# Optimization experiments

Measured on AMD Instinct MI355X. Metric: run time of the kernel, lower is better.

Reference implementation:

```python
"""One layer of a conditioned hybrid streaming-encoder trunk (post-norm, DeepNorm scaling).

Inputs:  x (BATCH, SEQ, D_MODEL) float32 residual stream, c (BATCH, D_MODEL) float32 per-sequence
         conditioning vector, plus per-layer parameters stacked on a leading DEPTH axis.
Output:  (BATCH, SEQ, D_MODEL) float32.

Per layer:
  token-mixing sub-layer: h = adaLN(x; c); one combined input projection partitioned into
    [S5 input | diff-attn q | diff-attn k | diff-attn v | gate_ssm | gate_attn];
    branch A = S5 complex-diagonal SSM (associative scan) + GELU/GLU, branch B = chunk-causal
    differential attention (NoPE); each branch projected to D_MODEL, merged by per-channel
    sigmoid gates, one output projection; x <- LN(alpha*x + gate_c * out).
  channel sub-layer: h = adaLN(x; c); convolutional GLU (causal depthwise conv width 3 on the gate
    half before SiLU); x <- LN(alpha*x + gate_c * out).
"""
import math
import jax, jax.numpy as jnp
from jax import lax

D_MODEL = 1024
BATCH = 16
SEQ = 4096
DEPTH = 1

CHUNK = 64
Q_BLOCK = 128
ATT_HEADS = 8
ATT_HEAD_DIM = 64
ATT_V_DIM = 2 * ATT_HEAD_DIM
ATT_QK_WIDTH = 2 * ATT_HEADS * ATT_HEAD_DIM
ATT_V_WIDTH = ATT_HEADS * ATT_V_DIM
SSM_GROUP = 16
SSM_WIDTH = D_MODEL
SSM_GROUPS = SSM_WIDTH // SSM_GROUP
SSM_STATE = 64
DT_MIN = 1e-3
DT_MAX = 1e-1
D_FF = 2816
CONV_W = 3
IN_WIDTH = SSM_WIDTH + 2 * ATT_QK_WIDTH + ATT_V_WIDTH + 2 * D_MODEL
DEEPNORM_ALPHA = (2.0 * DEPTH) ** 0.25
DEEPNORM_BETA = (8.0 * DEPTH) ** -0.25
LN_EPS = 1e-5
RMS_EPS = 1e-5


def _layernorm(x):
    xf = x.astype(jnp.float32)
    mu = jnp.mean(xf, axis=-1, keepdims=True)
    var = jnp.mean(jnp.square(xf - mu), axis=-1, keepdims=True)
    return ((xf - mu) * lax.rsqrt(var + LN_EPS)).astype(x.dtype)


def _cmul(ar, ai, br, bi):
    return ar * br - ai * bi, ar * bi + ai * br


def _s5_branch(u, lam_re, lam_im, log_dt, b_re, b_im, c_re, c_im, d_skip, w_glu, b_glu):
    bsz, seq, _ = u.shape
    ug = u.reshape(bsz, seq, SSM_GROUPS, SSM_GROUP)
    dt = jnp.exp(log_dt)[:, None]
    mag = jnp.exp(lam_re * dt)
    ab_re = mag * jnp.cos(lam_im * dt)
    ab_im = mag * jnp.sin(lam_im * dt)
    den = lam_re * lam_re + lam_im * lam_im
    nr = ab_re - 1.0
    ni = ab_im
    coef_re = (nr * lam_re + ni * lam_im) / den
    coef_im = (ni * lam_re - nr * lam_im) / den
    bb_re, bb_im = _cmul(coef_re[..., None], coef_im[..., None], b_re, b_im)
    bu_re = jnp.einsum('bsgc,gpc->bsgp', ug, bb_re)
    bu_im = jnp.einsum('bsgc,gpc->bsgp', ug, bb_im)
    a_re = jnp.broadcast_to(ab_re, (1, seq) + ab_re.shape)
    a_im = jnp.broadcast_to(ab_im, (1, seq) + ab_im.shape)

    def combine(left, right):
        a1r, a1i, b1r, b1i = left
        a2r, a2i, b2r, b2i = right
        ar, ai = _cmul(a2r, a2i, a1r, a1i)
        br, bi = _cmul(a2r, a2i, b1r, b1i)
        return ar, ai, br + b2r, bi + b2i

    _, _, s_re, s_im = lax.associative_scan(combine, (a_re, a_im, bu_re, bu_im), axis=1)
    y = jnp.einsum('bsgp,gcp->bsgc', s_re, c_re) - jnp.einsum('bsgp,gcp->bsgc', s_im, c_im)
    y = y.reshape(bsz, seq, SSM_WIDTH) + d_skip * u
    z = jax.nn.gelu(y)
    return z * jax.nn.sigmoid(z @ w_glu + b_glu)


def _diff_attention(q, k, v, lam, subln_g, lambda_init):
    bsz, seq = q.shape[0], q.shape[1]
    nb = seq // Q_BLOCK
    k1 = k[:, :, :, 0, :]
    k2 = k[:, :, :, 1, :]
    qb = q.reshape(bsz, nb, Q_BLOCK, ATT_HEADS, 2, ATT_HEAD_DIM).transpose(1, 0, 2, 3, 4, 5)
    key_chunk = jnp.arange(seq) // CHUNK
    scale = ATT_HEAD_DIM ** -0.5

    def block(args):
        qi, i = args
        q_chunk = (i * Q_BLOCK + jnp.arange(Q_BLOCK)) // CHUNK
        mask = key_chunk[None, :] <= q_chunk[:, None]
        s1 = jnp.einsum('bqhd,bkhd->bhqk', qi[:, :, :, 0, :], k1).astype(jnp.float32) * scale
        s2 = jnp.einsum('bqhd,bkhd->bhqk', qi[:, :, :, 1, :], k2).astype(jnp.float32) * scale
        p1 = jax.nn.softmax(jnp.where(mask, s1, -jnp.inf), axis=-1)
        p2 = jax.nn.softmax(jnp.where(mask, s2, -jnp.inf), axis=-1)
        w = (p1 - lam * p2).astype(v.dtype)
        return jnp.einsum('bhqk,bkhe->bqhe', w, v)

    o = lax.map(block, (qb, jnp.arange(nb)))
    o = o.transpose(1, 0, 2, 3, 4).reshape(bsz, seq, ATT_HEADS, ATT_V_DIM)
    of = o.astype(jnp.float32)
    of = of * lax.rsqrt(jnp.mean(of * of, axis=-1, keepdims=True) + RMS_EPS)
    o = (of.astype(o.dtype) * subln_g) * (1.0 - lambda_init)
    return o.reshape(bsz, seq, ATT_V_WIDTH)


def setup_inputs(seed: int = 0) -> dict:
    key = jax.random.key(seed)
    ks = jax.random.split(key, 40)
    f32 = jnp.float32
    L, D, G, P = DEPTH, D_MODEL, SSM_GROUPS, SSM_STATE

    def nrm(k, shape, std):
        return std * jax.random.normal(k, shape, f32)

    n = jnp.arange(P, dtype=f32)
    return {
        "x": nrm(ks[0], (BATCH, SEQ, D), 1.0),
        "c": nrm(ks[1], (BATCH, D), 1.0),
        "w_mod": nrm(ks[2], (L, D, 6 * D), 0.5 * D ** -0.5),
        "b_mod": nrm(ks[3], (L, 6 * D), 0.02),
        "w_in": nrm(ks[4], (L, D, IN_WIDTH), D ** -0.5),
        "ssm_lambda_re": -0.5 + nrm(ks[5], (L, G, P), 0.01),
        "ssm_lambda_im": math.pi * n + nrm(ks[6], (L, G, P), 0.01),
        "ssm_log_dt": jax.random.uniform(ks[7], (L, G), f32, math.log(DT_MIN), math.log(DT_MAX)),
        "ssm_b_re": nrm(ks[8], (L, G, P, SSM_GROUP), (2.0 * SSM_GROUP) ** -0.5),
        "ssm_b_im": nrm(ks[9], (L, G, P, SSM_GROUP), (2.0 * SSM_GROUP) ** -0.5),
        "ssm_c_re": nrm(ks[10], (L, G, SSM_GROUP, P), (2.0 * P) ** -0.5),
        "ssm_c_im": nrm(ks[11], (L, G, SSM_GROUP, P), (2.0 * P) ** -0.5),
        "ssm_d": nrm(ks[12], (L, SSM_WIDTH), 1.0),
        "ssm_w_glu": nrm(ks[13], (L, SSM_WIDTH, SSM_WIDTH), SSM_WIDTH ** -0.5),
        "ssm_b_glu": nrm(ks[14], (L, SSM_WIDTH), 0.02),
        "att_lambda_q1": nrm(ks[15], (L, ATT_HEAD_DIM), 0.1),
        "att_lambda_k1": nrm(ks[16], (L, ATT_HEAD_DIM), 0.1),
        "att_lambda_q2": nrm(ks[17], (L, ATT_HEAD_DIM), 0.1),
        "att_lambda_k2": nrm(ks[18], (L, ATT_HEAD_DIM), 0.1),
        "att_subln_g": 1.0 + nrm(ks[19], (L, ATT_V_DIM), 0.02),
        "w_branch_ssm": nrm(ks[20], (L, SSM_WIDTH, D), SSM_WIDTH ** -0.5),
        "w_branch_att": nrm(ks[21], (L, ATT_V_WIDTH, D), ATT_V_WIDTH ** -0.5),
        "w_out": nrm(ks[22], (L, D, D), DEEPNORM_BETA * D ** -0.5),
        "ln1_g": 1.0 + nrm(ks[23], (L, D), 0.02),
        "ln1_b": nrm(ks[24], (L, D), 0.02),
        "w_up": nrm(ks[25], (L, D, 2 * D_FF), D ** -0.5),
        "conv_w": nrm(ks[26], (L, CONV_W, 1, D_FF), CONV_W ** -0.5),
        "conv_b": nrm(ks[27], (L, D_FF), 0.02),
        "w_down": nrm(ks[28], (L, D_FF, D), DEEPNORM_BETA * D_FF ** -0.5),
        "ln2_g": 1.0 + nrm(ks[29], (L, D), 0.02),
        "ln2_b": nrm(ks[30], (L, D), 0.02),
    }


def reference(x, c, w_mod, b_mod, w_in, ssm_lambda_re, ssm_lambda_im, ssm_log_dt, ssm_b_re, ssm_b_im,
              ssm_c_re, ssm_c_im, ssm_d, ssm_w_glu, ssm_b_glu, att_lambda_q1, att_lambda_k1,
              att_lambda_q2, att_lambda_k2, att_subln_g, w_branch_ssm, w_branch_att, w_out,
              ln1_g, ln1_b, w_up, conv_w, conv_b, w_down, ln2_g, ln2_b):
    bsz, seq, _ = x.shape
    cond = jax.nn.silu(c)
    splits = [SSM_WIDTH, SSM_WIDTH + ATT_QK_WIDTH, SSM_WIDTH + 2 * ATT_QK_WIDTH,
              SSM_WIDTH + 2 * ATT_QK_WIDTH + ATT_V_WIDTH,
              SSM_WIDTH + 2 * ATT_QK_WIDTH + ATT_V_WIDTH + D_MODEL]
    for l in range(DEPTH):
        lambda_init = 0.8 - 0.6 * math.exp(-0.3 * l)
        mod = (cond @ w_mod[l] + b_mod[l])[:, None, :]
        sh1, sc1, g1, sh2, sc2, g2 = jnp.split(mod, 6, axis=-1)

        h = _layernorm(x) * (1.0 + sc1) + sh1
        proj = h @ w_in[l]
        u, q, k, v, gs, ga = jnp.split(proj, splits, axis=-1)
        y_ssm = _s5_branch(u, ssm_lambda_re[l], ssm_lambda_im[l], ssm_log_dt[l], ssm_b_re[l],
                           ssm_b_im[l], ssm_c_re[l], ssm_c_im[l], ssm_d[l], ssm_w_glu[l], ssm_b_glu[l])
        lq1 = att_lambda_q1[l].astype(jnp.float32)
        lk1 = att_lambda_k1[l].astype(jnp.float32)
        lq2 = att_lambda_q2[l].astype(jnp.float32)
        lk2 = att_lambda_k2[l].astype(jnp.float32)
        lam = jnp.exp(jnp.sum(lq1 * lk1)) - jnp.exp(jnp.sum(lq2 * lk2)) + lambda_init
        y_att = _diff_attention(q.reshape(bsz, seq, ATT_HEADS, 2, ATT_HEAD_DIM),
                                k.reshape(bsz, seq, ATT_HEADS, 2, ATT_HEAD_DIM),
                                v.reshape(bsz, seq, ATT_HEADS, ATT_V_DIM),
                                lam, att_subln_g[l], lambda_init)
        merged = (jax.nn.sigmoid(gs) * (y_ssm @ w_branch_ssm[l])
                  + jax.nn.sigmoid(ga) * (y_att @ w_branch_att[l]))
        out = merged @ w_out[l]
        x = _layernorm(DEEPNORM_ALPHA * x + g1 * out) * ln1_g[l] + ln1_b[l]

        h2 = _layernorm(x) * (1.0 + sc2) + sh2
        a, val = jnp.split(h2 @ w_up[l], 2, axis=-1)
        a = lax.conv_general_dilated(a, conv_w[l], window_strides=(1,), padding=[(CONV_W - 1, 0)],
                                     dimension_numbers=('NWC', 'WIO', 'NWC'),
                                     feature_group_count=D_FF) + conv_b[l]
        f = (jax.nn.silu(a) * val) @ w_down[l]
        x = _layernorm(DEEPNORM_ALPHA * x + g2 * f) * ln2_g[l] + ln2_b[l]
    return x
```

## Files before the change

kernel.hip:

```cpp
#include <hip/hip_runtime.h>
#include <hip/hip_cooperative_groups.h>
#include <cstdio>
#include <cstdint>
namespace cg = cooperative_groups;
namespace pg8 {
#define PG8_LAS __attribute__((address_space(3)))
typedef unsigned short bf16_t;
typedef short bf16x8 __attribute__((ext_vector_type(8)));
typedef float f32x4 __attribute__((ext_vector_type(4)));
typedef unsigned u32x4 __attribute__((ext_vector_type(4)));
constexpr int BM = 256, BK = 64, HALF = 128, HTB = HALF * BK * 2  , STAGE_BYTES = 8 * HTB, NXCD = 8, WGM = 8;

__host__ __device__ __forceinline__ int lds_byte(int r, int c) { const int st = (r >> 4) * 2 + (c >> 5), rr = r & 15, cc = c & 31, ob = rr * 64 + cc * 2; return st * 1024 + (ob ^ (((ob >> 9) & 1) << 5)); }
__host__ __device__ __forceinline__ void stage_rc(int b, int& R, int& C) { const int st = b / 1024, sb = b % 1024, swz = sb ^ (((sb >> 9) & 1) << 5); R = (st >> 1) * 16 + swz / 64; C = (st & 1) * 32 + (swz % 64) / 2; }
__host__ __device__ __forceinline__ int perm32(int rho) { const int n = rho >> 4, i = rho & 15; return 8 * (i >> 2) + 4 * n + (i & 3); }

struct Unit { int pm, pn; };
struct Gemm { const bf16_t* A; const bf16_t* Bt; int lda, ldb, K; };

struct StaticOrder {
    int nM, nN, nwg, G, c;
    __host__ __device__ void init(int M, int N, int G_, int c_) { nM = M / BM; nN = N / BM; nwg = nM * nN; G = G_; c = c_; }
    __host__ __device__ bool next(int i, Unit& u) const {
        const long L = (long)i * G + c; if (L >= nwg) return false;
        int wgid = (int)L; { const int q = nwg / NXCD, r = nwg % NXCD, xcd = wgid % NXCD, off = wgid / NXCD; wgid = (xcd < r ? xcd * (q + 1) : r * (q + 1) + (xcd - r) * q) + off; }
        const int nig = WGM * nN, gid = wgid / nig, fm = gid * WGM, gsz = (nM - fm) < WGM ? (nM - fm) : WGM;
        u.pm = fm + ((wgid % nig) % gsz); u.pn = (wgid % nig) / gsz; return true;
    }
    __device__ __forceinline__ void a_ready(const Unit&) const {}
    __device__ __forceinline__ void done(const Unit&) const {}
};

__device__ __forceinline__ unsigned cvt_pk_bf16(float lo, float hi) { unsigned r; asm volatile("v_cvt_pk_bf16_f32 %0, %1, %2" : "=v"(r) : "v"(lo), "v"(hi)); return r; }

__device__ __forceinline__ float bf_lo(unsigned u) { return __uint_as_float(u << 16); }
__device__ __forceinline__ float bf_hi(unsigned u) { return __uint_as_float(u & 0xffff0000u); }
__device__ __forceinline__ float sigmoidf_fast(float x) { return __builtin_amdgcn_rcpf(1.0f + __expf(-x)); }
__device__ __forceinline__ void unpack8(const u32x4 w, float (&f)[8]) { f[0] = bf_lo(w.x); f[1] = bf_hi(w.x); f[2] = bf_lo(w.y); f[3] = bf_hi(w.y); f[4] = bf_lo(w.z); f[5] = bf_hi(w.z); f[6] = bf_lo(w.w); f[7] = bf_hi(w.w); }
enum { EP_PROJ = 0, EP_GLU = 1, EP_BS = 2, EP_BA = 3, EP_OUT = 4, EP_UP = 5, EP_DOWN = 6, EP_UPC = 7 };
template <int MODE> struct Epi {
    static constexpr bool PERM = (MODE != EP_OUT && MODE != EP_DOWN), AFTER_DRAIN = false;
    bf16_t* O; int ldo;
    const bf16_t* X1; int ldx1;
    const bf16_t* X2; int ldx2;
    const float* bias;
    float* F; const float* R; const float* gate; float alpha;
    float qscale;
    bf16_t* S0; bf16_t* S1; bf16_t* S2; const float* cw; const float* cb;
    __device__ __forceinline__ void operator()(const f32x4 (&acc)[2][2][4][2], const Unit& u, int wr, int wc, int fr, int fq) const {
        if constexpr (MODE == EP_UPC) {
            constexpr int FFc = 2816;
            const int lane_ = (int)(threadIdx.x & 63);
            const int src1 = (lane_ & 48) | ((fr + 15) & 15), src2 = (lane_ & 48) | ((fr + 14) & 15);
            const int row0 = u.pm * BM + wr * 64 + fr, fb0 = u.pn * 128 + wc * 16 + 4 * fq;
            f32x4 w0v[2], w1v[2], w2v[2], cbv[2];
#pragma unroll
            for (int bj = 0; bj < 2; ++bj) { w0v[bj] = *(const f32x4*)(cw + fb0 + bj * 64); w1v[bj] = *(const f32x4*)(cw + FFc + fb0 + bj * 64); w2v[bj] = *(const f32x4*)(cw + 2 * FFc + fb0 + bj * 64); cbv[bj] = *(const f32x4*)(cb + fb0 + bj * 64); }
#pragma unroll
            for (int ai = 0; ai < 2; ++ai)
#pragma unroll
                for (int m = 0; m < 4; ++m) {
                    const int row = row0 + ai * HALF + m * 16; const int strip = row >> 6;
#pragma unroll
                    for (int bj = 0; bj < 2; ++bj) {
                        const int fb = fb0 + bj * 64;
                        const f32x4 A = acc[ai][bj][m][0], V = acc[ai][bj][m][1];
                        const f32x4 Ap = acc[ai][bj][m > 0 ? m - 1 : 0][0];
                        float g[4];
#pragma unroll
                        for (int i = 0; i < 4; ++i) {
                            const float c1 = __shfl(A[i], src1), c2 = __shfl(A[i], src2);
                            float p1 = c1, p2 = c2;
                            if (m > 0) { const float d1 = __shfl(Ap[i], src1), d2 = __shfl(Ap[i], src2); p1 = (fr >= 1) ? c1 : d1; p2 = (fr >= 2) ? c2 : d2; }
                            const float cv = w0v[bj][i] * p2 + w1v[bj][i] * p1 + w2v[bj][i] * A[i] + cbv[bj][i];
                            g[i] = cv * sigmoidf_fast(cv) * V[i];
                        }
                        typedef unsigned u32x2 __attribute__((ext_vector_type(2)));
                        if (m == 0 && fr < 2) {
                            u32x2 wa; wa.x = cvt_pk_bf16(A[0], A[1]); wa.y = cvt_pk_bf16(A[2], A[3]);
                            u32x2 wv; wv.x = cvt_pk_bf16(V[0], V[1]); wv.y = cvt_pk_bf16(V[2], V[3]);
                            *(u32x2*)(S0 + ((size_t)strip * 2 + fr) * FFc + fb) = wa; *(u32x2*)(S1 + ((size_t)strip * 2 + fr) * FFc + fb) = wv;
                        } else {
                            u32x2 wg; wg.x = cvt_pk_bf16(g[0], g[1]); wg.y = cvt_pk_bf16(g[2], g[3]);
                            *(u32x2*)(O + (size_t)row * ldo + fb) = wg;
                        }
                        if (m == 3 && fr >= 14) { u32x2 wa; wa.x = cvt_pk_bf16(A[0], A[1]); wa.y = cvt_pk_bf16(A[2], A[3]); *(u32x2*)(S2 + ((size_t)strip * 2 + (fr - 14)) * FFc + fb) = wa; }
                    }
                    asm volatile("" ::: "memory");
                }
        } else
        if constexpr (PERM) {
            const int row0 = u.pm * BM + wr * 64 + fr, col0 = u.pn * BM + wc * 32 + 8 * fq;
            float sc = 1.f; if (MODE == EP_PROJ) { const int colt = u.pn * BM; if (colt >= 1024 && colt < 2048) sc = qscale; }
            float bv[2][8];
            if (MODE == EP_GLU) {
#pragma unroll
                for (int bj = 0; bj < 2; ++bj) { const f32x4 b0 = *(const f32x4*)(bias + col0 + bj * HALF), b1 = *(const f32x4*)(bias + col0 + bj * HALF + 4);
                    bv[bj][0] = b0[0]; bv[bj][1] = b0[1]; bv[bj][2] = b0[2]; bv[bj][3] = b0[3]; bv[bj][4] = b1[0]; bv[bj][5] = b1[1]; bv[bj][6] = b1[2]; bv[bj][7] = b1[3]; }
            }
#pragma unroll
            for (int ai = 0; ai < 2; ++ai)
#pragma unroll
                for (int m = 0; m < 4; ++m) {
                    const size_t row = (size_t)(row0 + ai * HALF + m * 16);
#pragma unroll
                    for (int bj = 0; bj < 2; ++bj) {
                        const int col = col0 + bj * HALF;
                        float v[8];
#pragma unroll
                        for (int j = 0; j < 4; ++j) { v[j] = acc[ai][bj][m][0][j]; v[4 + j] = acc[ai][bj][m][1][j]; }
                        if (MODE == EP_PROJ) {
#pragma unroll
                            for (int j = 0; j < 8; ++j) v[j] *= sc;
                        }
                        if (MODE == EP_GLU) {
                            float z[8]; unpack8(*(const u32x4*)(X1 + row * ldx1 + col), z);
#pragma unroll
                            for (int j = 0; j < 8; ++j) v[j] = z[j] * sigmoidf_fast(v[j] + bv[bj][j]);
                        }
                        if (MODE == EP_BS) {
                            float gt[8]; unpack8(*(const u32x4*)(X1 + row * ldx1 + col), gt);
#pragma unroll
                            for (int j = 0; j < 8; ++j) v[j] = sigmoidf_fast(gt[j]) * v[j];
                        }
                        if (MODE == EP_BA) {
                            float gt[8], m1[8]; unpack8(*(const u32x4*)(X1 + row * ldx1 + col), gt); unpack8(*(const u32x4*)(X2 + row * ldx2 + col), m1);
#pragma unroll
                            for (int j = 0; j < 8; ++j) v[j] = m1[j] + sigmoidf_fast(gt[j]) * v[j];
                        }
                        u32x4 w; w.x = cvt_pk_bf16(v[0], v[1]); w.y = cvt_pk_bf16(v[2], v[3]); w.z = cvt_pk_bf16(v[4], v[5]); w.w = cvt_pk_bf16(v[6], v[7]);
                        *(u32x4*)(O + row * ldo + col) = w;
                    }
                    asm volatile("" ::: "memory");
                }
        } else {
            const int row0 = u.pm * BM + wr * 64 + fr, col0 = u.pn * BM + wc * 32 + 4 * fq;
            const float* gp = gate + (size_t)((u.pm * BM) >> 12) * 6144;
            f32x4 gv[2][2];
#pragma unroll
            for (int bj = 0; bj < 2; ++bj)
#pragma unroll
                for (int n = 0; n < 2; ++n) gv[bj][n] = *(const f32x4*)(gp + col0 + bj * HALF + n * 16);
#pragma unroll
            for (int ai = 0; ai < 2; ++ai)
#pragma unroll
                for (int m = 0; m < 4; ++m) {
                    const size_t off = (size_t)(row0 + ai * HALF + m * 16) * 1024 + col0;
#pragma unroll
                    for (int bj = 0; bj < 2; ++bj)
#pragma unroll
                        for (int n = 0; n < 2; ++n) { const f32x4 rs = *(const f32x4*)(R + off + bj * HALF + n * 16);
                            *(f32x4*)(F + off + bj * HALF + n * 16) = rs * alpha + gv[bj][n] * acc[ai][bj][m][n]; }
                    asm volatile("" ::: "memory");
                }
        }
    }
};

template <class Epi, class Sched, bool ALIGN_EPI = false, bool SP2 = false>
__device__ __forceinline__ void gemm_phase(PG8_LAS unsigned char* lds, const Gemm g, const Sched& S, const Epi& E) {
    int tid_ = threadIdx.x; asm volatile("" : "+v"(tid_)); const int tid = tid_, wid = __builtin_amdgcn_readfirstlane(tid >> 6), lane = tid & 63, wr = wid >> 2, wc = wid & 3, fr = lane & 15, fq = lane >> 4;
    const int K = g.K, nt = K / BK;
    unsigned voffA[2], voffB[2];
#pragma unroll
    for (int i = 0; i < 2; ++i) { int R, C; stage_rc(tid * 16 + i * 8192, R, C); const int Rb = Epi::PERM ? ((R & ~31) + perm32(R & 31)) : R;
        voffA[i] = (unsigned)(R * g.lda + C) * 2u; voffB[i] = (unsigned)(Rb * g.ldb + C) * 2u; }
    const size_t kstep = (size_t)(BK * 2);
    const size_t hstepA = (size_t)HALF * g.lda * 2, hstepB = (size_t)HALF * g.ldb * 2;
    const size_t tstepA = 2 * hstepA, tstepB = 2 * hstepB;
    const unsigned ldsw = (unsigned)wid * 1024u;
    const int aoff = lds_byte(wr * 64 + fr, fq * 8), boff = lds_byte(wc * 32 + fr, fq * 8);
#define PG8_SA(b, h) (((b) * 2 + (h)) * HTB)
#define PG8_SB(b, h) ((4 + (b) * 2 + (h)) * HTB)
#define PG8_STAGE(bufoff, gbase, voff) do { _Pragma("unroll") for (int _i = 0; _i < 2; ++_i) \
        __builtin_amdgcn_global_load_lds((const unsigned*)((const char*)(gbase) + (voff)[_i]), (PG8_LAS unsigned*)(lds + (bufoff) + ldsw + _i * 8192), 16, 0, 0); } while (0)
#define PG8_LDA(dst, b, h) do { _Pragma("unroll") for (int m = 0; m < 4; ++m) _Pragma("unroll") for (int k = 0; k < 2; ++k) dst[m][k] = *(const PG8_LAS bf16x8*)(lds + PG8_SA(b, h) + aoff + m * 2048 + k * 1024); } while (0)
#define PG8_LDB(dst, b, h) do { _Pragma("unroll") for (int n = 0; n < 2; ++n) _Pragma("unroll") for (int k = 0; k < 2; ++k) dst[n][k] = *(const PG8_LAS bf16x8*)(lds + PG8_SB(b, h) + boff + n * 2048 + k * 1024); } while (0)
#define PG8_MMA(ai, bj, At, Bt) do { __builtin_amdgcn_s_setprio(1); _Pragma("unroll") for (int m = 0; m < 4; ++m) _Pragma("unroll") for (int n = 0; n < 2; ++n) _Pragma("unroll") for (int k = 0; k < 2; ++k) \
        acc[ai][bj][m][n] = __builtin_amdgcn_mfma_f32_16x16x32_bf16(Bt[n][k], At[m][k], acc[ai][bj][m][n], 0, 0, 0); __builtin_amdgcn_s_setprio(0); } while (0)
#define PG8_WAIT_V(n) asm volatile("s_waitcnt vmcnt(" #n ")" ::: "memory")
#define PG8_WAIT_L(n) asm volatile("s_waitcnt lgkmcnt(" #n ")" ::: "memory")
#define PG8_BAR __builtin_amdgcn_s_barrier()
#define PG8_SCHED __builtin_amdgcn_sched_barrier(0)
    Unit cur, nxt; int ui = 0;
    if (!S.next(0, cur)) return;
    f32x4 acc[2][2][4][2];
#pragma unroll
    for (int a = 0; a < 2; ++a)
#pragma unroll
        for (int b = 0; b < 2; ++b)
#pragma unroll
            for (int m = 0; m < 4; ++m)
#pragma unroll
                for (int n = 0; n < 2; ++n) acc[a][b][m][n] = (f32x4){0.f, 0.f, 0.f, 0.f};
    bf16x8 At[4][2], B0[2][2], B1[2][2];
    const char* cA = (const char*)g.A + (size_t)cur.pm * tstepA; const char* cB = (const char*)g.Bt + (size_t)cur.pn * tstepB;
    S.a_ready(cur);
    if constexpr (SP2) {
        PG8_STAGE(PG8_SB(0, 0), cB, voffB); PG8_STAGE(PG8_SB(0, 1), cB + hstepB, voffB); PG8_STAGE(PG8_SA(0, 0), cA, voffA); PG8_STAGE(PG8_SA(0, 1), cA + hstepA, voffA);
        if (wr == 1) PG8_BAR;
        PG8_WAIT_V(2); PG8_BAR;
        PG8_STAGE(PG8_SB(1, 0), cB + kstep, voffB); PG8_STAGE(PG8_SA(1, 0), cA + kstep, voffA); PG8_STAGE(PG8_SB(1, 1), cB + hstepB + kstep, voffB);
        PG8_WAIT_V(6); PG8_BAR;
    } else {
        PG8_STAGE(PG8_SB(0, 0), cB, voffB); PG8_STAGE(PG8_SA(0, 0), cA, voffA); PG8_STAGE(PG8_SB(0, 1), cB + hstepB, voffB); PG8_STAGE(PG8_SA(0, 1), cA + hstepA, voffA);
        if (wr == 1) PG8_BAR;
        PG8_WAIT_V(4); PG8_BAR;
        PG8_STAGE(PG8_SB(1, 0), cB + kstep, voffB); PG8_STAGE(PG8_SA(1, 0), cA + kstep, voffA); PG8_STAGE(PG8_SB(1, 1), cB + hstepB + kstep, voffB);
        PG8_WAIT_V(6); PG8_BAR;
    }
    for (;;) {
        const bool has_next = S.next(ui + 1, nxt);
        const char* nA = has_next ? (const char*)g.A + (size_t)nxt.pm * tstepA : cA; const char* nB = has_next ? (const char*)g.Bt + (size_t)nxt.pn * tstepB : cB;
        for (int t = 0; t < nt; t += 2) {
            const bool last = (t == nt - 2);
            const char* a1 = cA + (size_t)(t + 1) * kstep;
            const char* a2 = last ? nA : cA + (size_t)(t + 2) * kstep; const char* b2 = last ? nB : cB + (size_t)(t + 2) * kstep;
            const char* a3 = a2 + kstep; const char* b3 = b2 + kstep;
            if (last && has_next) S.a_ready(nxt);
            if constexpr (SP2) {
            PG8_LDB(B0, 0, 0); PG8_LDB(B1, 0, 1); PG8_SCHED; PG8_LDA(At, 0, 0); PG8_STAGE(PG8_SA(1, 1), a1 + hstepA, voffA);
            PG8_WAIT_V(8); PG8_WAIT_L(0); PG8_BAR; PG8_MMA(0, 0, At, B0); PG8_MMA(0, 1, At, B1); PG8_BAR; PG8_SCHED;
            PG8_LDA(At, 0, 1); PG8_STAGE(PG8_SB(0, 0), b2, voffB); PG8_STAGE(PG8_SB(0, 1), b2 + hstepB, voffB); PG8_STAGE(PG8_SA(0, 0), a2, voffA);
            PG8_WAIT_V(8); PG8_WAIT_L(0); PG8_BAR; PG8_MMA(1, 0, At, B0); PG8_MMA(1, 1, At, B1); PG8_BAR; PG8_SCHED;
            PG8_LDB(B0, 1, 0); PG8_LDB(B1, 1, 1); PG8_SCHED; PG8_LDA(At, 1, 0); PG8_STAGE(PG8_SA(0, 1), a2 + hstepA, voffA);
            PG8_WAIT_V(8); PG8_WAIT_L(0); PG8_BAR; PG8_MMA(0, 0, At, B0); PG8_MMA(0, 1, At, B1); PG8_BAR; PG8_SCHED;
            PG8_LDA(At, 1, 1); PG8_STAGE(PG8_SB(1, 0), b3, voffB); PG8_STAGE(PG8_SB(1, 1), b3 + hstepB, voffB); PG8_STAGE(PG8_SA(1, 0), a3, voffA);
            PG8_WAIT_V(8); PG8_WAIT_L(0); PG8_BAR; PG8_MMA(1, 0, At, B0); PG8_MMA(1, 1, At, B1); PG8_BAR; PG8_SCHED;
            } else {
            PG8_LDB(B0, 0, 0); PG8_SCHED; PG8_LDA(At, 0, 0); PG8_STAGE(PG8_SA(1, 1), a1 + hstepA, voffA);
            PG8_WAIT_L(8); PG8_BAR; PG8_WAIT_L(0); PG8_MMA(0, 0, At, B0); PG8_BAR; PG8_SCHED;
            PG8_LDB(B1, 0, 1); PG8_STAGE(PG8_SB(0, 0), b2, voffB);
            PG8_BAR; PG8_WAIT_L(0); PG8_MMA(0, 1, At, B1); PG8_BAR;
            PG8_LDA(At, 0, 1); PG8_STAGE(PG8_SA(0, 0), a2, voffA);
            PG8_BAR; PG8_WAIT_L(0); PG8_MMA(1, 0, At, B0); PG8_BAR; PG8_SCHED;
            PG8_STAGE(PG8_SB(0, 1), b2 + hstepB, voffB);
            PG8_WAIT_V(6); PG8_BAR; PG8_MMA(1, 1, At, B1); PG8_BAR;
            PG8_LDB(B0, 1, 0); PG8_SCHED; PG8_LDA(At, 1, 0); PG8_STAGE(PG8_SA(0, 1), a2 + hstepA, voffA);
            PG8_WAIT_L(8); PG8_BAR; PG8_WAIT_L(0); PG8_MMA(0, 0, At, B0); PG8_BAR; PG8_SCHED;
            PG8_LDB(B1, 1, 1); PG8_STAGE(PG8_SB(1, 0), b3, voffB);
            PG8_BAR; PG8_WAIT_L(0); PG8_MMA(0, 1, At, B1); PG8_BAR;
            PG8_LDA(At, 1, 1); PG8_STAGE(PG8_SA(1, 0), a3, voffA);
            PG8_BAR; PG8_WAIT_L(0); PG8_MMA(1, 0, At, B0); PG8_BAR; PG8_SCHED;
            PG8_STAGE(PG8_SB(1, 1), b3 + hstepB, voffB);
            PG8_WAIT_V(6); PG8_BAR; PG8_MMA(1, 1, At, B1); PG8_BAR;
            }
        }
        if constexpr (ALIGN_EPI) { if (wr == 0) PG8_BAR; }
        if constexpr (!Epi::AFTER_DRAIN) { E(acc, cur, wr, wc, fr, fq); S.done(cur); }
        if (!has_next) break;
#pragma unroll
        for (int a = 0; a < 2; ++a)
#pragma unroll
            for (int b = 0; b < 2; ++b)
#pragma unroll
                for (int m = 0; m < 4; ++m)
#pragma unroll
                    for (int n = 0; n < 2; ++n) acc[a][b][m][n] = (f32x4){0.f, 0.f, 0.f, 0.f};
        cur = nxt; cA = nA; cB = nB; ++ui;
        if constexpr (ALIGN_EPI) { if (wr == 1) PG8_BAR; }
    }
    PG8_WAIT_V(0);
    if constexpr (!ALIGN_EPI) { if (wr == 0) PG8_BAR; }
    PG8_BAR;
    if constexpr (Epi::AFTER_DRAIN) { E.fused(acc, cur, wr, wc, fr, fq, lds, wid, lane); S.done(cur); }
#undef PG8_SA
#undef PG8_SB
#undef PG8_STAGE
#undef PG8_LDA
#undef PG8_LDB
#undef PG8_MMA
#undef PG8_WAIT_V
#undef PG8_WAIT_L
#undef PG8_BAR
#undef PG8_SCHED
}
}

#include <hip/hip_bf16.h>
#include <cmath>
namespace attn_body {
using bf16=__hip_bfloat16;
using bf16x8=__attribute__((ext_vector_type(8)))short;
using s16x4=__attribute__((ext_vector_type(4)))short;
using f32x16=__attribute__((ext_vector_type(16)))float;
using u32x4=__attribute__((ext_vector_type(4)))unsigned;
constexpr int SEQ=4096,D=64,DM=6144,OP=2048;
constexpr int NW=8,QBLK=32,QB=QBLK*NW,KVBLK=64,NQB=SEQ/QB;
constexpr int ATTN_PITCH=DM, ATTN_UNIT_ROWS=QB;
__device__ __forceinline__ int crow(int r,int hi){return (r&3)+8*(r>>2)+4*hi;}
#define SBAR() __builtin_amdgcn_sched_barrier(0)
__device__ __forceinline__ void cmask(f32x16&p0,f32x16&p1,int jb,int qrel,int hi){
  const float NEG=-INFINITY;
  if(jb>(qrel>>6)){
  #pragma unroll
  for(int r=0;r<16;++r){p0[r]=NEG;p1[r]=NEG;}}
}

constexpr int NSLOT=3, SLOTB=8192;
constexpr int LDS_K=0, LDS_V=NSLOT*SLOTB, LDS_WS=2*NSLOT*SLOTB, LDS_OST=LDS_WS+NW*64*4, LDS_BYTES=LDS_OST+NW*4096;
constexpr float C2=0.125f*1.4426950408889634f;
__device__ __forceinline__ void glds16(const void*gsrc,unsigned lds_dst){unsigned keep;
  asm volatile("s_mov_b32 %0, m0\n\ts_mov_b32 m0, %2\n\ts_nop 0\n\tglobal_load_lds_dwordx4 %1, off\n\ts_mov_b32 m0, %0":"=&s"(keep):"v"(gsrc),"s"(lds_dst):"memory");}
__device__ __forceinline__ float max3f(float a,float b,float c){float r;asm("v_max3_f32 %0, %1, %2, %3":"=v"(r):"v"(a),"v"(b),"v"(c));return r;}
__device__ __forceinline__ float max2f(float a,float b){float r;asm("v_max_f32_e32 %0, %1, %2":"=v"(r):"v"(a),"v"(b));return r;}
__device__ __forceinline__ float fadd_s(float a,float b){float r;asm("v_add_f32_e32 %0, %1, %2":"=v"(r):"v"(a),"v"(b));return r;}
__device__ __forceinline__ float fsub_s(float a,float b){float r;asm("v_sub_f32_e32 %0, %1, %2":"=v"(r):"v"(a),"v"(b));return r;}
typedef float f32x2_t __attribute__((ext_vector_type(2))); typedef __bf16 bf16x2_t __attribute__((ext_vector_type(2)));
__device__ __forceinline__ unsigned cvtpk_s(float lo,float hi){f32x2_t v={lo,hi};bf16x2_t b=__builtin_convertvector(v,bf16x2_t);return __builtin_bit_cast(unsigned,b);}
#define WAIT_BAR(N) asm volatile("s_waitcnt vmcnt(" #N ") lgkmcnt(0)\n\ts_barrier":::"memory")

__device__ __forceinline__ void qkt(f32x16&p0,f32x16&p1,const char*Kslot,const bf16x8*qr,const f32x16&negm,int r32,int hi){
  const char*kb=Kslot+hi*1024+r32*16;
  #pragma unroll
  for(int d0=0;d0<4;++d0){
    const bf16x8 b0=*reinterpret_cast<const bf16x8*>(kb+d0*2048);
    const bf16x8 b1=*reinterpret_cast<const bf16x8*>(kb+d0*2048+512);
    if(d0==0){p0=__builtin_amdgcn_mfma_f32_32x32x16_bf16(b0,qr[0],negm,0,0,0);p1=__builtin_amdgcn_mfma_f32_32x32x16_bf16(b1,qr[0],negm,0,0,0);}
    else{p0=__builtin_amdgcn_mfma_f32_32x32x16_bf16(b0,qr[d0],p0,0,0,0);p1=__builtin_amdgcn_mfma_f32_32x32x16_bf16(b1,qr[d0],p1,0,0,0);}}
}
typedef __attribute__((address_space(3))) const char* lds_cptr;
typedef short v4i16_t __attribute__((ext_vector_type(4)));
__device__ __forceinline__ void kload8(bf16x8*kf,lds_cptr kp){
  kf[0]=*(const __attribute__((address_space(3))) bf16x8*)(kp);      kf[1]=*(const __attribute__((address_space(3))) bf16x8*)(kp+512);
  kf[2]=*(const __attribute__((address_space(3))) bf16x8*)(kp+2048); kf[3]=*(const __attribute__((address_space(3))) bf16x8*)(kp+2560);
  kf[4]=*(const __attribute__((address_space(3))) bf16x8*)(kp+4096); kf[5]=*(const __attribute__((address_space(3))) bf16x8*)(kp+4608);
  kf[6]=*(const __attribute__((address_space(3))) bf16x8*)(kp+6144); kf[7]=*(const __attribute__((address_space(3))) bf16x8*)(kp+6656);
}
__device__ __forceinline__ void kload2(bf16x8*kf,lds_cptr kp,int j){ kf[2*j]=*(const __attribute__((address_space(3))) bf16x8*)(kp+j*2048); kf[2*j+1]=*(const __attribute__((address_space(3))) bf16x8*)(kp+j*2048+512); }
__device__ __forceinline__ s16x4 vtr(lds_cptr p){ return __builtin_bit_cast(s16x4,__builtin_amdgcn_ds_read_tr16_b64_v4i16((__attribute__((address_space(3))) v4i16_t*)p)); }
__device__ __forceinline__ float rowmax(const f32x16&p0,const f32x16&p1){
  float a=max3f(p0[0],p0[1],p1[0]),b=max3f(p0[2],p0[3],p1[1]);a=max3f(a,p1[2],p1[3]);
  #pragma unroll
  for(int r=4;r<16;r+=4){a=max3f(a,p0[r],p0[r+1]);b=max3f(b,p0[r+2],p0[r+3]);a=max3f(a,p1[r],p1[r+1]);b=max3f(b,p1[r+2],p1[r+3]);}
  const float m=max2f(a,b);
  auto rr=__builtin_amdgcn_permlane32_swap(__float_as_uint(m),__float_as_uint(m),false,false);
  return max2f(__uint_as_float(rr[0]),__uint_as_float(rr[1]));
}
__device__ __forceinline__ void pv(f32x16*o,int vb,bf16x8 pa0,bf16x8 pa1,bf16x8 pa2,bf16x8 pa3){
  #pragma unroll
  for(int d0=0;d0<2;++d0){s16x4 lo[4],hi[4];
    #pragma unroll
    for(int ks=0;ks<4;++ks){
      asm volatile("ds_read_b64_tr_b16 %0,%1 offset:%c2":"=&v"(lo[ks]):"v"(vb),"i"(d0*4096+ks*1024):"memory");
      asm volatile("ds_read_b64_tr_b16 %0,%1 offset:%c2":"=&v"(hi[ks]):"v"(vb),"i"(d0*4096+ks*1024+512):"memory");}
    asm volatile("s_waitcnt lgkmcnt(0)":::"memory");SBAR();
    #define PK(k) (bf16x8){lo[k][0],lo[k][1],lo[k][2],lo[k][3],hi[k][0],hi[k][1],hi[k][2],hi[k][3]}
    o[d0]=__builtin_amdgcn_mfma_f32_32x32x16_bf16(pa0,PK(0),o[d0],0,0,0);
    o[d0]=__builtin_amdgcn_mfma_f32_32x32x16_bf16(pa1,PK(1),o[d0],0,0,0);
    o[d0]=__builtin_amdgcn_mfma_f32_32x32x16_bf16(pa2,PK(2),o[d0],0,0,0);
    o[d0]=__builtin_amdgcn_mfma_f32_32x32x16_bf16(pa3,PK(3),o[d0],0,0,0);
    #undef PK
  }
}

#ifndef ATTN_STORE16
#define ATTN_STORE16(p,v) (*(u32x4*)(p)=(v))
#endif
template<int THRL> __device__ __forceinline__ void attn_unit(int b,int h,int hv,int os,int qb,const bf16*Q,const bf16*__restrict__ K,const bf16*__restrict__ V,bf16*O,char*shm){
  int tid_=threadIdx.x; asm volatile("":"+v"(tid_)); const int tid=tid_,lane=tid&63,r32=lane&31,hi=lane>>5; const int wid=__builtin_amdgcn_readfirstlane(tid>>6);
  const long rowbase=(long)b*SEQ; const int q0=qb*QB;
  const bf16*Qw=Q+(rowbase+q0+wid*QBLK)*DM+h*D;
  const bf16*Kh=K+rowbase*DM+h*D,*Vh=V+rowbase*DM+hv*D;
  const unsigned lds0=(unsigned)(uintptr_t)shm;
  float*wsf=(float*)(shm+LDS_WS)+wid*64;
  const bf16*ksrc=Kh+(long)lane*DM+wid*8;
  const bf16*vsrc=Vh+(long)(16*(wid&3)+(lane>>2))*DM+(wid>>2)*32+(lane&3)*8;
  const unsigned kdst=lds0+LDS_K+wid*1024, vdst=lds0+LDS_V+wid*1024;
  #define DMA_K(t,slot) glds16(ksrc+(long)(t)*KVBLK*DM,(unsigned)__builtin_amdgcn_readfirstlane(kdst+(slot)))
  #define DMA_V(t,slot) glds16(vsrc+(long)(t)*KVBLK*DM,(unsigned)__builtin_amdgcn_readfirstlane(vdst+(slot)))
  const int vb0=(int)(lds0+LDS_V)+((lane>>4)&1)*32+(lane&3)*8+(4*hi+((lane&15)>>2))*64;
  const char*Kbase=shm+LDS_K; bf16x8 kf[8];
  const lds_cptr shm3=(lds_cptr)shm; const lds_cptr kp0=shm3+LDS_K+hi*1024+r32*16; const lds_cptr vp0=shm3+LDS_V+((lane>>4)&1)*32+(lane&3)*8+(4*hi+((lane&15)>>2))*64;
  const int NT=(q0+QB)/KVBLK;
  DMA_K(0,0);DMA_V(0,0);DMA_K(1,SLOTB);
  bf16x8 qr[4];
  #pragma unroll
  for(int d0=0;d0<4;++d0)qr[d0]=*reinterpret_cast<const bf16x8*>(&Qw[(long)r32*DM+d0*16+hi*8]);
  float mhat=0.f,l_reg=0.f;f32x16 o[2];o[0]=f32x16{};o[1]=f32x16{};f32x16 negm=f32x16{};asm volatile("":"+v"(negm));
  const int qrel=wid*QBLK+r32;
  #define CMASK(P0,P1,t) do{int jb_=(t)-(NT-4); if(jb_>=0)cmask(P0,P1,jb_,qrel,hi);}while(0)
  bool resc=false;
  #define START(P0,P1) do{ const float rm=rowmax(P0,P1); resc=false; \
    { const float dl=rm; mhat=fadd_s(mhat,dl); \
      _Pragma("unroll") for(int r=0;r<16;++r){P0[r]=fsub_s(P0[r],dl);P1[r]=fsub_s(P1[r],dl);} \
      _Pragma("unroll") for(int r=0;r<16;++r)negm[r]=-mhat; asm volatile("":"+v"(negm)); } \
    _Pragma("unroll") for(int r=0;r<16;++r)P0[r]=__builtin_amdgcn_exp2f(P0[r]); }while(0)
  #define RESC() do{ if(resc){ asm volatile("s_waitcnt lgkmcnt(0)":::"memory"); \
      _Pragma("unroll") for(int d_=0;d_<2;++d_) _Pragma("unroll") for(int r=0;r<16;++r)o[d_][r]*=wsf[crow(r,hi)]; } }while(0)
  f32x16 pA0,pA1,pB0,pB1;
  int sl_prev=0,sl_cur=0,sl_next=SLOTB;
  #define ROT() do{sl_prev=sl_cur;sl_cur=sl_next;sl_next=(sl_next==(NSLOT-1)*SLOTB)?0:sl_next+SLOTB;}while(0)
  DMA_K(2,2*SLOTB);
  WAIT_BAR(3);
  qkt(pA0,pA1,Kbase,qr,negm,r32,hi);asm volatile("s_nop 15\n\ts_nop 7":"+v"(pA0),"+v"(pA1));CMASK(pA0,pA1,0);
  START(pA0,pA1);
  _Pragma("unroll") for(int r=0;r<16;++r)pA1[r]=__builtin_amdgcn_exp2f(pA1[r]);
  WAIT_BAR(0);
  DMA_K(3,0);DMA_V(1,SLOTB);
  ROT();
  kload8(kf,kp0+sl_cur);
  WAIT_BAR(2);
  s16x4 vlo[8],vhi[8]; u32x4 pw0,pw1,pw2,pw3;
  #define PKW(P,B) cvtpk_s(P[B],P[B+1])
  #define PAF(k) __builtin_bit_cast(bf16x8,pw##k)
  #define VFR(i) (bf16x8){vlo[i][0],vlo[i][1],vlo[i][2],vlo[i][3],vhi[i][0],vhi[i][1],vhi[i][2],vhi[i][3]}
  #define PIN(x) asm volatile("":"+v"(x))
  #define MX3(a,b,c) __builtin_fmaxf(__builtin_fmaxf((a),(b)),(c))
  #define GAPA(MF,A0,A1,A2,A3,W0,W1,PW) do{ MF; sacc+=A0; sacc+=A1; sacc+=A2; sacc+=A3; PIN(sacc); W0; W1; PIN(PW); SBAR(); }while(0)
  #define EX(v) __builtin_amdgcn_exp2f(v)
  #define GAPB(MF,X,B) do{ MF; X[B]=EX(X[B]); X[B+1]=EX(X[B+1]); X[B+2]=EX(X[B+2]); X[B+3]=EX(X[B+3]); PIN(X); SBAR(); }while(0)
  #define VRD(i) do{ vlo[i]=vtr(vp_+(((i)>>2)*4096+((i)&3)*1024)); vhi[i]=vtr(vp_+(((i)>>2)*4096+((i)&3)*1024+512)); }while(0)
  #define KRD(G,j) do{ if(G){ kload2(kf,kp0+sl_next,j); SBAR(); } }while(0)
  #define STEP(C0,C1,P0,P1,t,GK,GV,GL) do{ SBAR(); \
    const lds_cptr vp_=vp0+sl_prev; \
    VRD(0); SBAR(); float sacc=(P0[0]+P0[1]); \
    GAPA(C0=__builtin_amdgcn_mfma_f32_32x32x16_bf16(kf[0],qr[0],negm,0,0,0), P0[2],P0[3],P0[4],P0[5],     pw0[0]=PKW(P0,0), pw0[1]=PKW(P0,2), pw0); \
    VRD(4); SBAR(); GAPA(C1=__builtin_amdgcn_mfma_f32_32x32x16_bf16(kf[1],qr[0],negm,0,0,0), P0[6],P0[7],P0[8],P0[9],     pw0[2]=PKW(P0,4), pw0[3]=PKW(P0,6), pw0); \
    VRD(1); SBAR(); GAPA(C0=__builtin_amdgcn_mfma_f32_32x32x16_bf16(kf[2],qr[1],C0,0,0,0),   P0[10],P0[11],P0[12],P0[13], pw1[0]=PKW(P0,8), pw1[1]=PKW(P0,10), pw1); \
    VRD(5); SBAR(); GAPA(C1=__builtin_amdgcn_mfma_f32_32x32x16_bf16(kf[3],qr[1],C1,0,0,0),   P0[14],P0[15],P1[0],P1[1],   pw1[2]=PKW(P0,12),pw1[3]=PKW(P0,14), pw1); \
    VRD(2); SBAR(); GAPA(C0=__builtin_amdgcn_mfma_f32_32x32x16_bf16(kf[4],qr[2],C0,0,0,0),   P1[2],P1[3],P1[4],P1[5],     pw2[0]=PKW(P1,0), pw2[1]=PKW(P1,2), pw2); \
    VRD(6); SBAR(); GAPA(C1=__builtin_amdgcn_mfma_f32_32x32x16_bf16(kf[5],qr[2],C1,0,0,0),   P1[6],P1[7],P1[8],P1[9],     pw2[2]=PKW(P1,4), pw2[3]=PKW(P1,6), pw2); \
    VRD(3); SBAR(); GAPA(C0=__builtin_amdgcn_mfma_f32_32x32x16_bf16(kf[6],qr[3],C0,0,0,0),   P1[10],P1[11],P1[12],P1[13], pw3[0]=PKW(P1,8), pw3[1]=PKW(P1,10), pw3); \
    VRD(7); SBAR(); GAPA(C1=__builtin_amdgcn_mfma_f32_32x32x16_bf16(kf[7],qr[3],C1,0,0,0),   P1[14],P1[15],0.f,0.f,       pw3[2]=PKW(P1,12),pw3[3]=PKW(P1,14), pw3); \
    l_reg+=sacc; \
    if(GK){DMA_K((t)+3,sl_cur);} if(GV){DMA_V((t)+1,sl_next);} \
    CMASK(C0,C1,t); \
    { float a=MX3(C0[0],C0[1],C1[0]),b=MX3(C0[2],C0[3],C1[1]); a=MX3(a,C1[2],C1[3]); \
      _Pragma("unroll") for(int r=4;r<16;r+=4){a=MX3(a,C0[r],C0[r+1]);b=MX3(b,C0[r+2],C0[r+3]);a=MX3(a,C1[r],C1[r+1]);b=MX3(b,C1[r+2],C1[r+3]);} \
      float rm=__builtin_fmaxf(a,b); { auto rr=__builtin_amdgcn_permlane32_swap(__float_as_uint(rm),__float_as_uint(rm),false,false); rm=__builtin_fmaxf(__uint_as_float(rr[0]),__uint_as_float(rr[1])); } \
      resc=false; \
      if(__builtin_expect(__any(rm>(float)THRL),0)){ const float dl=__builtin_fmaxf(rm,0.f); mhat+=dl; \
        _Pragma("unroll") for(int r=0;r<16;++r){C0[r]-=dl;C1[r]-=dl;} \
        _Pragma("unroll") for(int r=0;r<16;++r)negm[r]=-mhat; asm volatile("":"+v"(negm)); \
        const float f=__builtin_amdgcn_exp2f(-dl); l_reg*=f; if(hi==0)wsf[r32]=f; resc=true; } } \
    SBAR(); \
    GAPB(o[0]=__builtin_amdgcn_mfma_f32_32x32x16_bf16(PAF(0),VFR(0),o[0],0,0,0), C0,0); \
    GAPB(o[1]=__builtin_amdgcn_mfma_f32_32x32x16_bf16(PAF(0),VFR(4),o[1],0,0,0), C0,4); \
    KRD(GL,0); GAPB(o[0]=__builtin_amdgcn_mfma_f32_32x32x16_bf16(PAF(1),VFR(1),o[0],0,0,0), C0,8); \
    KRD(GL,1); GAPB(o[1]=__builtin_amdgcn_mfma_f32_32x32x16_bf16(PAF(1),VFR(5),o[1],0,0,0), C0,12); \
    KRD(GL,2); GAPB(o[0]=__builtin_amdgcn_mfma_f32_32x32x16_bf16(PAF(2),VFR(2),o[0],0,0,0), C1,0); \
    KRD(GL,3); GAPB(o[1]=__builtin_amdgcn_mfma_f32_32x32x16_bf16(PAF(2),VFR(6),o[1],0,0,0), C1,4); \
    GAPB(o[0]=__builtin_amdgcn_mfma_f32_32x32x16_bf16(PAF(3),VFR(3),o[0],0,0,0), C1,8); \
    GAPB(o[1]=__builtin_amdgcn_mfma_f32_32x32x16_bf16(PAF(3),VFR(7),o[1],0,0,0), C1,12); \
    }while(0)
  int t=1;
  #undef CMASK
  #define CMASK(P0,P1,t) do{}while(0)
  for(;t+5<NT;t+=2){
    STEP(pB0,pB1,pA0,pA1,t,true,true,true);     WAIT_BAR(2); RESC(); ROT();
    STEP(pA0,pA1,pB0,pB1,t+1,true,true,true);   WAIT_BAR(2); RESC(); ROT();
  }
  #undef CMASK
  #define CMASK(P0,P1,t) do{int jb_=(t)-(NT-4); if(jb_>=0)cmask(P0,P1,jb_,qrel,hi);}while(0)
  #define ENDW(tt) do{ if((tt)+3<NT){WAIT_BAR(2);} else if((tt)+2<NT){WAIT_BAR(1);} else {WAIT_BAR(0);} }while(0)
  for(;t+1<NT;t+=2){
    STEP(pB0,pB1,pA0,pA1,t,(t+3<NT),(t+1<NT),(t+1<NT));       ENDW(t);   RESC(); ROT();
    STEP(pA0,pA1,pB0,pB1,t+1,(t+4<NT),(t+2<NT),(t+2<NT));     ENDW(t+1); RESC(); ROT();
  }
  STEP(pB0,pB1,pA0,pA1,NT-1,false,false,false); RESC();
  { float sacc=pB0[0]+pB0[1]; _Pragma("unroll") for(int r=2;r<16;++r)sacc+=pB0[r]; _Pragma("unroll") for(int r=0;r<16;++r)sacc+=pB1[r]; l_reg+=sacc;
    pw0=(u32x4){PKW(pB0,0),PKW(pB0,2),PKW(pB0,4),PKW(pB0,6)};pw1=(u32x4){PKW(pB0,8),PKW(pB0,10),PKW(pB0,12),PKW(pB0,14)};pw2=(u32x4){PKW(pB1,0),PKW(pB1,2),PKW(pB1,4),PKW(pB1,6)};pw3=(u32x4){PKW(pB1,8),PKW(pB1,10),PKW(pB1,12),PKW(pB1,14)};
    SBAR(); pv(o,vb0+sl_cur,PAF(0),PAF(1),PAF(2),PAF(3)); }
  #undef PKW
  #undef PAF
  #undef VFR
  #undef PIN
  #undef MX3
  #undef GAPA
  #undef GAPB
  #undef EX
  #undef VRD
  #undef KRD
  #undef STEP
  #undef ENDW
  {auto rr=__builtin_amdgcn_permlane32_swap(__float_as_uint(l_reg),__float_as_uint(l_reg),false,false);l_reg=__uint_as_float(rr[0])+__uint_as_float(rr[1]);}
  if(hi==0)wsf[32+r32]=l_reg;asm volatile("s_waitcnt lgkmcnt(0)":::"memory");
  float rli[16];
  #pragma unroll
  for(int r=0;r<16;++r)rli[r]=__builtin_amdgcn_rcpf(wsf[32+crow(r,hi)]);
  bf16*Ow=O+(rowbase+q0+wid*QBLK)*OP+os*D;
  { bf16*stg=(bf16*)(shm+LDS_OST)+wid*2048;
    #pragma unroll
    for(int r=0;r<16;++r){const int orow=crow(r,hi);
      #pragma unroll
      for(int d0=0;d0<2;++d0)stg[orow*64+d0*32+r32]=__float2bfloat16(o[d0][r]*rli[r]);}
    asm volatile("s_waitcnt lgkmcnt(0)":::"memory");
    #pragma unroll
    for(int i=0;i<4;++i){const int row=i*8+(lane>>3),ch=lane&7; const u32x4 v=*(const u32x4*)(stg+row*64+ch*8); ATTN_STORE16(Ow+(long)row*OP+ch*8,v);} }
  asm volatile("s_waitcnt lgkmcnt(0)\n\ts_barrier":::"memory");
  #undef DMA_K
  #undef DMA_V
  #undef CMASK
  #undef START
  #undef RESC
  #undef ROT
}
constexpr int ATTN_LDS_BYTES=LDS_BYTES;
#undef SBAR
#undef WAIT_BAR
}


constexpr int NB = 16, T = 4096, D = 1024, M = NB * T, INW = 6144, FF = 2816, NG = 64, NP = 64;
constexpr float LN_EPS = 1e-5f, RMS_EPS = 1e-5f;
constexpr float DN_ALPHA = 1.189207115002721f;
constexpr float LAMBDA_INIT = 0.2f;
constexpr int NWAVES = 8, NTHREADS = 512;
constexpr size_t MiB = 1u << 20;
constexpr size_t WS_MODP = 0;
constexpr size_t WS_MOD = 6 * MiB;
constexpr size_t WS_WIN = 8 * MiB, WS_WGLU = 20 * MiB, WS_WBS = 22 * MiB, WS_WBA = 24 * MiB, WS_WOUT = 26 * MiB, WS_WUP = 28 * MiB, WS_WDOWN = 40 * MiB;
constexpr size_t WS_PROJ = 64 * MiB;
constexpr size_t WS_HB = 832 * MiB;
constexpr size_t WS_END = 960 * MiB;
constexpr int LDS_BYTES = 147456;
constexpr size_t WS_CTL = 7 * MiB, CTL_ZERO_BYTES = 64 * 1024;
constexpr int CW_BAR = 1024, CW_QUEUE = 8192;
constexpr int LDSCTL_OFF = 131072, MISC_OFF = LDSCTL_OFF + 320;

#define GAS __attribute__((address_space(1)))
#define LAS __attribute__((address_space(3)))
typedef unsigned short bf16;
typedef unsigned v4u __attribute__((ext_vector_type(4)));
typedef unsigned v2u __attribute__((ext_vector_type(2)));
typedef float f32x4 __attribute__((ext_vector_type(4)));
typedef float f32x16 __attribute__((ext_vector_type(16)));
typedef short bf16x8 __attribute__((ext_vector_type(8)));
#define LDS_WAIT() asm volatile("s_waitcnt lgkmcnt(0)" ::: "memory")
__device__ __forceinline__ unsigned f2bf(float f) { unsigned u = __builtin_bit_cast(unsigned, f); return (u + 0x7fffu + ((u >> 16) & 1u)) >> 16; }
typedef float f32x2_t __attribute__((ext_vector_type(2))); typedef __bf16 bf16x2_t __attribute__((ext_vector_type(2)));
__device__ __forceinline__ unsigned pk2(float lo, float hi) { f32x2_t v = {lo, hi}; bf16x2_t b = __builtin_convertvector(v, bf16x2_t); return __builtin_bit_cast(unsigned, b); }
__device__ __forceinline__ float bfl(unsigned u) { return __uint_as_float(u << 16); }
__device__ __forceinline__ float bfh(unsigned u) { return __uint_as_float(u & 0xffff0000u); }
__device__ __forceinline__ float wave_sum(float v) {
#pragma unroll
    for (int o = 1; o < 64; o <<= 1) v += __shfl_xor(v, o);
    return v;
}
__device__ __forceinline__ float sigm(float x) { return 1.0f / (1.0f + __expf(-x)); }

struct Args { const float* in[31]; float* out; unsigned char* ws; };
typedef const Args __attribute__((address_space(4)))* KArgs;
__device__ __forceinline__ KArgs kargs() { unsigned long long p = (unsigned long long)__builtin_amdgcn_kernarg_segment_ptr(); asm volatile("" : "+s"(p)); return (KArgs)p; }

typedef GAS unsigned gu32;
#define XB_TMO      128
#define XB_XCNT(j)  (256  + 64 * (j))
#define XB_XSUB(j)  (1280 + 64 * (j))
#define XB_XGEN(j)  (2304 + 64 * (j))
#define XB_TOP      3328
#define XB_TOPGEN   3392
#define XCD_BAR_WORDS 3456
#define XB_SPIN_CAP (1u << 18)

__device__ __forceinline__ unsigned xb_ld(unsigned* p)              { return __hip_atomic_load(p, __ATOMIC_RELAXED, __HIP_MEMORY_SCOPE_AGENT); }
__device__ __forceinline__ unsigned xb_add(unsigned* p, unsigned v) { return __hip_atomic_fetch_add(p, v, __ATOMIC_RELAXED, __HIP_MEMORY_SCOPE_AGENT); }
__device__ __forceinline__ unsigned xb_xcc_id() { return (unsigned)__builtin_amdgcn_s_getreg((3 << 11) | 20) & 0xFu; }
#define XB_SPIN(cond, bar) do { unsigned _sp = 0; while (cond) { __builtin_amdgcn_s_sleep(1); \
    if ((++_sp & 255u) == 0u) { if (xb_ld(&(bar)[XB_TMO])) break; if (_sp > XB_SPIN_CAP) { atomicAdd(&(bar)[XB_TMO], 1u); break; } } } } while (0)

struct XcdBarrier {
    unsigned* bar; unsigned x;
    volatile LAS unsigned* st;
};

__device__ __forceinline__ XcdBarrier xcd_barrier_post(unsigned* bar, volatile LAS unsigned* st) {
    XcdBarrier b; b.bar = bar; b.x = xb_xcc_id(); b.st = st;
    if (threadIdx.x == 0) (void)xb_add(&bar[XB_XCNT(b.x)], 1u);
    return b;
}
__device__ __forceinline__ void xcd_barrier_complete(unsigned* bar, unsigned x, unsigned& nloc, unsigned& nx) {
    const unsigned G = gridDim.x * gridDim.y * gridDim.z;
    unsigned sum, cnt, mine, sp = 0u;
    for (;;) {
        sum = 0u; cnt = 0u; mine = 0u;
#pragma unroll
        for (unsigned j = 0; j < 16; ++j) { const unsigned c = xb_ld(&bar[XB_XCNT(j)]); sum += c; cnt += (c > 0u) ? 1u : 0u; mine = (j == x) ? c : mine; }
        if (sum == G) break;
        __builtin_amdgcn_s_sleep(1);
        if ((++sp & 255u) == 0u) { if (xb_ld(&bar[XB_TMO])) break; if (sp > XB_SPIN_CAP) { atomicAdd(&bar[XB_TMO], 1u); break; } }
    }
    nloc = mine > 0u ? mine : 1u; nx = cnt > 0u ? cnt : 1u;
}

__device__ __forceinline__ void xcd_barrier(const XcdBarrier& b) {
    asm volatile("s_waitcnt vmcnt(0)" ::: "memory");
    __syncthreads();
    if (threadIdx.x == 0) {
        unsigned* bar = b.bar;
        __builtin_amdgcn_s_waitcnt(0);
        unsigned nloc = b.st[0], nx = b.st[1];
        if (nloc == 0u) { xcd_barrier_complete(bar, b.x, nloc, nx); b.st[0] = nloc; b.st[1] = nx; }
        const unsigned old = xb_add(&bar[XB_XSUB(b.x)], 1u);
        const unsigned gen = old / nloc;
        if (old + 1u == (gen + 1u) * nloc) {
            __builtin_amdgcn_fence(__ATOMIC_RELEASE, "agent");
            asm volatile("s_waitcnt vmcnt(0)" ::: "memory");
            const unsigned og = xb_add(&bar[XB_TOP], 1u);
            const unsigned tg = og / nx;
            if (og + 1u == (tg + 1u) * nx) xb_add(&bar[XB_TOPGEN], 1u);
            else XB_SPIN(xb_ld(&bar[XB_TOPGEN]) == tg, bar);
            __builtin_amdgcn_fence(__ATOMIC_ACQUIRE, "agent");
            xb_add(&bar[XB_XGEN(b.x)], 1u);
            asm volatile("s_waitcnt vmcnt(0)" ::: "memory");
        } else {
            XB_SPIN(xb_ld(&bar[XB_XGEN(b.x)]) == gen, bar);
            __builtin_amdgcn_fence(__ATOMIC_ACQUIRE, "agent");
            asm volatile("s_waitcnt vmcnt(0)" ::: "memory");
        }
    }
    __syncthreads();
}


template <bool UPPERM = false> __device__ __forceinline__ void p0_transpose_item(const float* W, int K, int N, bf16* WT, LAS float* scr, int item, int lane) {
    const int nblk = N / 32, kb = item / nblk, nb = item % nblk, k0 = 64 * kb, n0 = 32 * nb;
#pragma unroll 8
    for (int i = 0; i < 32; ++i) { const int kk = 2 * i + (lane >> 5); scr[kk * 33 + (lane & 31)] = W[(size_t)(k0 + kk) * N + n0 + (lane & 31)]; }
    LDS_WAIT(); asm volatile("" ::: "memory");
    const int c = lane & 7;
#pragma unroll
    for (int j = 0; j < 4; ++j) { const int n = (lane >> 3) + 8 * j; const LAS float* s = scr + (8 * c) * 33 + n;
        v4u o; o.x = pk2(s[0 * 33], s[1 * 33]); o.y = pk2(s[2 * 33], s[3 * 33]); o.z = pk2(s[4 * 33], s[5 * 33]); o.w = pk2(s[6 * 33], s[7 * 33]);
        int dr = n0 + n; if (UPPERM) { const int f = dr >= FF ? dr - FF : dr; dr = 8 * (f >> 2) + (dr >= FF ? 4 : 0) + (f & 3); }
        *(v4u*)(WT + (size_t)dr * K + k0 + 8 * c) = o; }
    LDS_WAIT(); asm volatile("" ::: "memory");
}

__device__ __forceinline__ void p0_mod_item(const float* c, const float* w_mod, const float* b_mod, float* part, int item, int lane) {
    const int cgp = item % 96, ks = item / 96, col = cgp * 64 + lane;
    float acc[16];
#pragma unroll
    for (int b = 0; b < 16; ++b) acc[b] = 0.f;
    for (int kk = 0; kk < 64; ++kk) {
        const int k = ks * 64 + kk;
        const float w = w_mod[(size_t)k * INW + col];
#pragma unroll
        for (int b = 0; b < 16; ++b) { const float cv = c[b * D + k]; acc[b] += (cv * sigm(cv)) * w; }
    }
    const float bm = (ks == 0) ? b_mod[col] : 0.f;
#pragma unroll
    for (int b = 0; b < 16; ++b) part[((size_t)ks * 16 + b) * INW + col] = acc[b] + bm;
}


__device__ __forceinline__ void ldrow(const float* p, int lane, f32x4 (&v)[4]) { const f32x4* xr = (const f32x4*)p + lane;
#pragma unroll
    for (int j = 0; j < 4; ++j) v[j] = xr[64 * j]; }
__device__ __forceinline__ void row_stats2(const f32x4 (&a)[4], const f32x4 (&b)[4], float& ma, float& ra, float& mb, float& rb) {
    float sa = 0.f, qa = 0.f, sb = 0.f, qb = 0.f;
#pragma unroll
    for (int j = 0; j < 4; ++j) { sa += (a[j].x + a[j].y) + (a[j].z + a[j].w); qa += (a[j].x * a[j].x + a[j].y * a[j].y) + (a[j].z * a[j].z + a[j].w * a[j].w);
                                  sb += (b[j].x + b[j].y) + (b[j].z + b[j].w); qb += (b[j].x * b[j].x + b[j].y * b[j].y) + (b[j].z * b[j].z + b[j].w * b[j].w); }
#pragma unroll
    for (int o = 1; o < 64; o <<= 1) { sa += __shfl_xor(sa, o); qa += __shfl_xor(qa, o); sb += __shfl_xor(sb, o); qb += __shfl_xor(qb, o); }
    ma = sa * (1.f / D); mb = sb * (1.f / D);
    ra = 1.f / sqrtf(fmaxf(qa * (1.f / D) - ma * ma, 0.f) + LN_EPS); rb = 1.f / sqrtf(fmaxf(qb * (1.f / D) - mb * mb, 0.f) + LN_EPS);
}
__device__ __forceinline__ void st_bf16row(bf16* orow, int lane, const f32x4 (&y)[4]) { v2u* o8 = (v2u*)orow + lane;
#pragma unroll
    for (int j = 0; j < 4; ++j) { v2u w; w.x = pk2(y[j].x, y[j].y); w.y = pk2(y[j].z, y[j].w); o8[64 * j] = w; } }
template <int MODE> __device__ __forceinline__ void ln_pass(const float* src, float* dstf, bf16* dsth, const float* g, const float* bta, const float* mod, int sh_off, int sc_off, int gw, int NGW, int lane) {
    f32x4 ca[4], cb[4], na[4], nb[4];
    int m = gw;
    if (m < M) { ldrow(src + (size_t)m * D, lane, ca); ldrow(src + (size_t)(m + NGW) * D, lane, cb); }
    for (; m < M; m += 2 * NGW) {
        const int mn = m + 2 * NGW;
        if (mn < M) { ldrow(src + (size_t)mn * D, lane, na); ldrow(src + (size_t)(mn + NGW) * D, lane, nb); }
        float ma, ra, mb, rb; row_stats2(ca, cb, ma, ra, mb, rb);
        if (MODE == 0) {
            const float* moda = mod + (size_t)(m >> 12) * INW; const float* modb = mod + (size_t)((m + NGW) >> 12) * INW;
#pragma unroll
            for (int j = 0; j < 4; ++j) { const f32x4 sca = ((const f32x4*)(moda + sc_off))[lane + 64 * j], sha = ((const f32x4*)(moda + sh_off))[lane + 64 * j];
                                          const f32x4 scb = ((const f32x4*)(modb + sc_off))[lane + 64 * j], shb = ((const f32x4*)(modb + sh_off))[lane + 64 * j];
                ca[j] = (ca[j] - ma) * ra * (sca + 1.0f) + sha; cb[j] = (cb[j] - mb) * rb * (scb + 1.0f) + shb; }
            st_bf16row(dsth + (size_t)m * D, lane, ca); st_bf16row(dsth + (size_t)(m + NGW) * D, lane, cb);
        } else {
#pragma unroll
            for (int j = 0; j < 4; ++j) { const f32x4 gg = ((const f32x4*)g)[lane + 64 * j], bb = ((const f32x4*)bta)[lane + 64 * j];
                ca[j] = (ca[j] - ma) * ra * gg + bb; cb[j] = (cb[j] - mb) * rb * gg + bb;
                ((f32x4*)(dstf + (size_t)m * D))[lane + 64 * j] = ca[j]; ((f32x4*)(dstf + (size_t)(m + NGW) * D))[lane + 64 * j] = cb[j]; }
            if (MODE == 1) {
                row_stats2(ca, cb, ma, ra, mb, rb);
                const float* moda = mod + (size_t)(m >> 12) * INW; const float* modb = mod + (size_t)((m + NGW) >> 12) * INW;
#pragma unroll
                for (int j = 0; j < 4; ++j) { const f32x4 sca = ((const f32x4*)(moda + sc_off))[lane + 64 * j], sha = ((const f32x4*)(moda + sh_off))[lane + 64 * j];
                                              const f32x4 scb = ((const f32x4*)(modb + sc_off))[lane + 64 * j], shb = ((const f32x4*)(modb + sh_off))[lane + 64 * j];
                    ca[j] = (ca[j] - ma) * ra * (sca + 1.0f) + sha; cb[j] = (cb[j] - mb) * rb * (scb + 1.0f) + shb; }
                st_bf16row(dsth + (size_t)m * D, lane, ca); st_bf16row(dsth + (size_t)(m + NGW) * D, lane, cb);
            }
        }
#pragma unroll
        for (int j = 0; j < 4; ++j) { ca[j] = na[j]; cb[j] = nb[j]; }
    }
}

__device__ __forceinline__ float gelu_tanh(float x) {
    const float u = 0.7978845608028654f * (x + 0.044715f * x * x * x);
    return x * __builtin_amdgcn_rcpf(1.0f + __expf(-2.0f * u));
}
__device__ __forceinline__ bf16x8 pack8(const float (&f)[8]) {
    v4u w; w.x = pk2(f[0], f[1]); w.y = pk2(f[2], f[3]); w.z = pk2(f[4], f[5]); w.w = pk2(f[6], f[7]); return __builtin_bit_cast(bf16x8, w);
}

__device__ __forceinline__ void ssm_item(KArgs a, int g, int bp, LAS unsigned char* wl, int lane) {
    const float* lam_re = a->in[5]; const float* lam_im = a->in[6]; const float* log_dt = a->in[7];
    const float* b_re = a->in[8]; const float* b_im = a->in[9]; const float* c_re = a->in[10]; const float* c_im = a->in[11]; const float* dsk = a->in[12];
    const bf16* proj = (const bf16*)(a->ws + WS_PROJ); bf16* zb = (bf16*)(a->ws + WS_HB);
    const int r = lane & 31, h = lane >> 5;
    const float dt = expf(log_dt[g]);
    float are[2], aim[2];
    bf16x8 bfr[4];
#pragma unroll
    for (int i = 0; i < 2; ++i) {
        const int p = r + 32 * i; const float lr = lam_re[g * NP + p], li = lam_im[g * NP + p];
        const float mag = expf(lr * dt), ar = mag * cosf(li * dt), ai = mag * sinf(li * dt);
        const float den = lr * lr + li * li, nr = ar - 1.0f, ni = ai;
        const float cr = (nr * lr + ni * li) / den, ci = (ni * lr - nr * li) / den;
        are[i] = ar; aim[i] = ai;
        const float* br = b_re + ((size_t)(g * NP + p)) * 16 + 8 * h; const float* bi = b_im + ((size_t)(g * NP + p)) * 16 + 8 * h;
        float fre[8], fim[8];
#pragma unroll
        for (int j = 0; j < 8; ++j) { fre[j] = cr * br[j] - ci * bi[j]; fim[j] = cr * bi[j] + ci * br[j]; }
        bfr[i] = pack8(fre); bfr[2 + i] = pack8(fim);
    }
    const int cch = lane & 15, kg = lane >> 4;
    bf16x8 cfr[4], dfr;
#pragma unroll
    for (int s = 0; s < 4; ++s) {
        const int p0 = 8 * s + 2 * kg; const float* cr = c_re + ((size_t)(g * 16 + cch)) * NP; const float* ci = c_im + ((size_t)(g * 16 + cch)) * NP;
        float f[8] = {cr[p0], -ci[p0], cr[p0 + 32], -ci[p0 + 32], cr[p0 + 1], -ci[p0 + 1], cr[p0 + 33], -ci[p0 + 33]};
        cfr[s] = pack8(f);
    }
    { float f[8];
#pragma unroll
      for (int j = 0; j < 8; ++j) f[j] = (kg < 2 && (8 * kg + j) == cch) ? dsk[g * 16 + cch] : 0.f;
      dfr = pack8(f); }
    const int b0 = 2 * bp;
    const int beta_r = (r >> 2) & 1, tok_r = 4 * (r >> 3) + (r & 3);
    const bf16* ua = proj + ((size_t)(b0 + beta_r) * T + tok_r) * INW + g * 16 + 8 * h;
    const bf16* ud = proj + ((size_t)b0 * T + cch) * INW + g * 16 + 8 * (kg & 1);
    bf16* zo = zb + ((size_t)b0 * T + 4 * kg) * D + g * 16 + cch;
    float sr[2] = {0.f, 0.f}, si[2] = {0.f, 0.f};
    LAS unsigned char* wrow = wl + (16 * h) * 272 + 8 * r;
    const LAS unsigned char* rrow = wl + cch * 272 + 16 * kg;
    bf16x8 af = *(const bf16x8*)(ua);
    for (int t0 = 0; t0 < T; t0 += 16) {
        const bf16x8 afc = af;
        if (t0 + 16 < T) af = *(const bf16x8*)(ua + (size_t)(t0 + 16) * INW);
        bf16x8 u0 = {0, 0, 0, 0, 0, 0, 0, 0}, u1 = {0, 0, 0, 0, 0, 0, 0, 0};
        if (kg < 2) { u0 = *(const bf16x8*)(ud + (size_t)t0 * INW); u1 = *(const bf16x8*)(ud + (size_t)(T + t0) * INW); }
        const f32x16 zz = {0.f, 0.f, 0.f, 0.f, 0.f, 0.f, 0.f, 0.f, 0.f, 0.f, 0.f, 0.f, 0.f, 0.f, 0.f, 0.f};
        const f32x16 bre0 = __builtin_amdgcn_mfma_f32_32x32x16_bf16(afc, bfr[0], zz, 0, 0, 0);
        const f32x16 bre1 = __builtin_amdgcn_mfma_f32_32x32x16_bf16(afc, bfr[1], zz, 0, 0, 0);
        const f32x16 bim0 = __builtin_amdgcn_mfma_f32_32x32x16_bf16(afc, bfr[2], zz, 0, 0, 0);
        const f32x16 bim1 = __builtin_amdgcn_mfma_f32_32x32x16_bf16(afc, bfr[3], zz, 0, 0, 0);
#pragma unroll
        for (int t = 0; t < 16; ++t) {
            const float nr0 = are[0] * sr[0] - aim[0] * si[0] + bre0[t], ni0 = are[0] * si[0] + aim[0] * sr[0] + bim0[t];
            const float nr1 = are[1] * sr[1] - aim[1] * si[1] + bre1[t], ni1 = are[1] * si[1] + aim[1] * sr[1] + bim1[t];
            sr[0] = nr0; si[0] = ni0; sr[1] = nr1; si[1] = ni1;
            v2u w; w.x = pk2(nr0, ni0); w.y = pk2(nr1, ni1);
            *(LAS v2u*)(wrow + t * 272) = w;
        }
        LDS_WAIT(); asm volatile("" ::: "memory");
#pragma unroll
        for (int be = 0; be < 2; ++be) {
            f32x4 y = {0.f, 0.f, 0.f, 0.f};
#pragma unroll
            for (int s = 0; s < 4; ++s) { const bf16x8 sa = *(const LAS bf16x8*)(rrow + be * 16 * 272 + 64 * s); y = __builtin_amdgcn_mfma_f32_16x16x32_bf16(sa, cfr[s], y, 0, 0, 0); }
            y = __builtin_amdgcn_mfma_f32_16x16x32_bf16(be ? u1 : u0, dfr, y, 0, 0, 0);
#pragma unroll
            for (int q = 0; q < 4; ++q) zo[((size_t)be * T + t0 + q) * D] = (bf16)pk2(gelu_tanh(y[q]), 0.f);
        }
        LDS_WAIT(); asm volatile("" ::: "memory");
    }
}

struct YRow { v4u a0, a1, b0, b1; };
__device__ __forceinline__ void yatt_load(const bf16* orow, int lane, YRow& r) {
    const int hh = lane >> 3, e0 = (lane & 7) * 16;
    const bf16* p1 = orow + (4 * hh + (e0 >> 6)) * 64 + (e0 & 63);
    r.a0 = *(const v4u*)(p1); r.a1 = *(const v4u*)(p1 + 8); r.b0 = *(const v4u*)(p1 + 128); r.b1 = *(const v4u*)(p1 + 136);
}
__device__ __forceinline__ void yatt_fin(const YRow& r, bf16* yrow, const float (&sg)[16], float lam, int lane) {
    const int hh = lane >> 3, e0 = (lane & 7) * 16;
    float o[16];
#pragma unroll
    for (int i = 0; i < 2; ++i) { const v4u a = i ? r.a1 : r.a0, b = i ? r.b1 : r.b0;
        o[8 * i + 0] = bfl(a.x) - lam * bfl(b.x); o[8 * i + 1] = bfh(a.x) - lam * bfh(b.x); o[8 * i + 2] = bfl(a.y) - lam * bfl(b.y); o[8 * i + 3] = bfh(a.y) - lam * bfh(b.y);
        o[8 * i + 4] = bfl(a.z) - lam * bfl(b.z); o[8 * i + 5] = bfh(a.z) - lam * bfh(b.z); o[8 * i + 6] = bfl(a.w) - lam * bfl(b.w); o[8 * i + 7] = bfh(a.w) - lam * bfh(b.w); }
    float ss = 0.f;
#pragma unroll
    for (int j = 0; j < 16; ++j) ss += o[j] * o[j];
    ss += __shfl_xor(ss, 1); ss += __shfl_xor(ss, 2); ss += __shfl_xor(ss, 4);
    const float rs = 1.f / sqrtf(ss * (1.f / 128.f) + RMS_EPS) * (1.0f - LAMBDA_INIT);
    float y[16];
#pragma unroll
    for (int j = 0; j < 16; ++j) y[j] = o[j] * rs * sg[j];
    v4u w0, w1; w0.x = pk2(y[0], y[1]); w0.y = pk2(y[2], y[3]); w0.z = pk2(y[4], y[5]); w0.w = pk2(y[6], y[7]); w1.x = pk2(y[8], y[9]); w1.y = pk2(y[10], y[11]); w1.z = pk2(y[12], y[13]); w1.w = pk2(y[14], y[15]);
    *(v4u*)(yrow + hh * 128 + e0) = w0; *(v4u*)(yrow + hh * 128 + e0 + 8) = w1;
}
__device__ __forceinline__ void yatt_pass(const bf16* OBp, bf16* PROJp, const float* subg, float lam, int gw, int NGW, int lane) {
    float sg[16];
#pragma unroll
    for (int j = 0; j < 16; ++j) sg[j] = subg[(lane & 7) * 16 + j];
    YRow c0, c1, c2, c3, n0, n1, n2, n3;
    int m = gw;
    if (m < M) { yatt_load(OBp + (size_t)m * 2048, lane, c0); yatt_load(OBp + (size_t)(m + NGW) * 2048, lane, c1); yatt_load(OBp + (size_t)(m + 2 * NGW) * 2048, lane, c2); yatt_load(OBp + (size_t)(m + 3 * NGW) * 2048, lane, c3); }
    for (; m < M; m += 4 * NGW) {
        const int mn = m + 4 * NGW;
        if (mn < M) { yatt_load(OBp + (size_t)mn * 2048, lane, n0); yatt_load(OBp + (size_t)(mn + NGW) * 2048, lane, n1); yatt_load(OBp + (size_t)(mn + 2 * NGW) * 2048, lane, n2); yatt_load(OBp + (size_t)(mn + 3 * NGW) * 2048, lane, n3); }
        yatt_fin(c0, PROJp + (size_t)m * INW + 1024, sg, lam, lane); yatt_fin(c1, PROJp + (size_t)(m + NGW) * INW + 1024, sg, lam, lane);
        yatt_fin(c2, PROJp + (size_t)(m + 2 * NGW) * INW + 1024, sg, lam, lane); yatt_fin(c3, PROJp + (size_t)(m + 3 * NGW) * INW + 1024, sg, lam, lane);
        c0 = n0; c1 = n1; c2 = n2; c3 = n3;
    }
}

__device__ __forceinline__ void up8(const v4u p, float (&f)[8]) { f[0] = bfl(p.x); f[1] = bfh(p.x); f[2] = bfl(p.y); f[3] = bfh(p.y); f[4] = bfl(p.z); f[5] = bfh(p.z); f[6] = bfl(p.w); f[7] = bfh(p.w); }
__device__ __forceinline__ void conv_item(bf16* proj, const float* cw, const float* cb, int item) {
    const int cc = item % (FF / 8), rr = item / (FF / 8), f0 = cc * 8, t0 = rr * 8;
    bf16* base = proj + (size_t)t0 * INW + f0;
    v4u pa[10], pv[8];
    const bool first = (t0 & (T - 1)) == 0;
    const v4u zero4 = {0u, 0u, 0u, 0u};
    pa[0] = first ? zero4 : *(const v4u*)(base - 2 * (size_t)INW); pa[1] = first ? zero4 : *(const v4u*)(base - (size_t)INW);
#pragma unroll
    for (int i = 0; i < 8; ++i) { pa[2 + i] = *(const v4u*)(base + (size_t)i * INW); pv[i] = *(const v4u*)(base + (size_t)i * INW + FF); }
    float w0[8], w1[8], w2[8], bb[8];
#pragma unroll
    for (int j = 0; j < 8; ++j) { w0[j] = cw[f0 + j]; w1[j] = cw[FF + f0 + j]; w2[j] = cw[2 * FF + f0 + j]; bb[j] = cb[f0 + j]; }
    float am2[8], am1[8];
    up8(pa[0], am2); up8(pa[1], am1);
#pragma unroll
    for (int i = 0; i < 8; ++i) {
        float a0[8], vv[8], o[8]; up8(pa[2 + i], a0); up8(pv[i], vv);
#pragma unroll
        for (int j = 0; j < 8; ++j) { const float cv = w0[j] * am2[j] + w1[j] * am1[j] + w2[j] * a0[j] + bb[j]; o[j] = cv * __builtin_amdgcn_rcpf(1.0f + __expf(-cv)) * vv[j]; am2[j] = am1[j]; am1[j] = a0[j]; }
        v4u w; w.x = pk2(o[0], o[1]); w.y = pk2(o[2], o[3]); w.z = pk2(o[4], o[5]); w.w = pk2(o[6], o[7]);
        *(v4u*)(base + (size_t)i * INW + FF) = w;
    }
}

__device__ __forceinline__ void convfix_item(bf16* Gb, const bf16* S0, const bf16* S1, const bf16* S2, const float* cw, const float* cb, int item) {
    const int cc = item % (FF / 8), sj = item / (FF / 8), j = sj & 1, s = sj >> 1, f0 = cc * 8;
    const bool first = (s & 63) == 0;
    const v4u z4 = {0u, 0u, 0u, 0u};
    const v4u l62 = first ? z4 : *(const v4u*)(S2 + ((size_t)(s - 1) * 2 + 0) * FF + f0), l63 = first ? z4 : *(const v4u*)(S2 + ((size_t)(s - 1) * 2 + 1) * FF + f0);
    const v4u a0 = *(const v4u*)(S0 + ((size_t)s * 2 + 0) * FF + f0), a1 = *(const v4u*)(S0 + ((size_t)s * 2 + 1) * FF + f0);
    const v4u vv = *(const v4u*)(S1 + ((size_t)s * 2 + j) * FF + f0);
    float pm2[8], pm1[8], ac[8], vf[8], o[8];
    if (j == 0) { up8(l62, pm2); up8(l63, pm1); up8(a0, ac); } else { up8(l63, pm2); up8(a0, pm1); up8(a1, ac); }
    up8(vv, vf);
#pragma unroll
    for (int q = 0; q < 8; ++q) { const float cv = cw[f0 + q] * pm2[q] + cw[FF + f0 + q] * pm1[q] + cw[2 * FF + f0 + q] * ac[q] + cb[f0 + q]; o[q] = cv * __builtin_amdgcn_rcpf(1.0f + __expf(-cv)) * vf[q]; }
    v4u w; w.x = pk2(o[0], o[1]); w.y = pk2(o[2], o[3]); w.z = pk2(o[4], o[5]); w.w = pk2(o[6], o[7]);
    *(v4u*)(Gb + ((size_t)s * 64 + j) * FF + f0) = w;
}

__global__ void __launch_bounds__(NTHREADS, 2) mk_fwd(Args args) {
    extern __shared__ __attribute__((aligned(16))) unsigned char lds[];
    cg::grid_group grid = cg::this_grid();
    LAS unsigned char* L = (LAS unsigned char*)lds;
    const int tid = threadIdx.x, lane = tid & 63, wave = __builtin_amdgcn_readfirstlane(tid >> 6);
    const int G = gridDim.x, bx = blockIdx.x;
    const int vcu = (G % 8 == 0) ? (bx % 8) * (G / 8) + bx / 8 : bx;
    const int gw = vcu * NWAVES + wave, NGW = G * NWAVES;
    unsigned char* ws = kargs()->ws;
    bf16* WinT = (bf16*)(ws + WS_WIN); bf16* WgluT = (bf16*)(ws + WS_WGLU); bf16* WbsT = (bf16*)(ws + WS_WBS); bf16* WbaT = (bf16*)(ws + WS_WBA);
    bf16* WoutT = (bf16*)(ws + WS_WOUT); bf16* WupT = (bf16*)(ws + WS_WUP); bf16* WdownT = (bf16*)(ws + WS_WDOWN);
    bf16* PROJ = (bf16*)(ws + WS_PROJ); bf16* HB = (bf16*)(ws + WS_HB);
    float* MODP = (float*)(ws + WS_MODP); float* MOD = (float*)(ws + WS_MOD);
    float* OUT = kargs()->out; bf16* OB = (bf16*)kargs()->out;
#define GSYNC_CG() do { __builtin_amdgcn_fence(__ATOMIC_RELEASE, "agent"); grid.sync(); __builtin_amdgcn_fence(__ATOMIC_ACQUIRE, "agent"); } while (0)
#define GSYNC() xcd_barrier(bar)
    for (int u = tid; u < (LDS_BYTES - LDSCTL_OFF) / 4; u += NTHREADS) ((LAS unsigned*)(L + LDSCTL_OFF))[u] = 0u;
    __syncthreads();
    const XcdBarrier bar = xcd_barrier_post((unsigned*)(ws + WS_CTL) + CW_BAR, (volatile LAS unsigned*)(L + MISC_OFF) + 8);

    {
        LAS float* scr = (LAS float*)(L + wave * 16384);
        constexpr int I_IN = (D / 64) * (INW / 32), I_SQ = (D / 64) * (D / 32), I_UP = (D / 64) * (2 * FF / 32), I_DN = (FF / 64) * (D / 32);
        constexpr int NITEMS = I_IN + 4 * I_SQ + I_UP + I_DN;
        for (int it = gw; it < NITEMS; it += NGW) {
            int r = it;
            if (r < I_IN) { p0_transpose_item(kargs()->in[4], D, INW, WinT, scr, r, lane); continue; } r -= I_IN;
            if (r < I_SQ) { p0_transpose_item(kargs()->in[13], D, D, WgluT, scr, r, lane); continue; } r -= I_SQ;
            if (r < I_SQ) { p0_transpose_item(kargs()->in[20], D, D, WbsT, scr, r, lane); continue; } r -= I_SQ;
            if (r < I_SQ) { p0_transpose_item(kargs()->in[21], D, D, WbaT, scr, r, lane); continue; } r -= I_SQ;
            if (r < I_SQ) { p0_transpose_item(kargs()->in[22], D, D, WoutT, scr, r, lane); continue; } r -= I_SQ;
            if (r < I_UP) { p0_transpose_item<true>(kargs()->in[25], D, 2 * FF, WupT, scr, r, lane); continue; } r -= I_UP;
            p0_transpose_item(kargs()->in[28], FF, D, WdownT, scr, r, lane);
        }
        for (int it = gw; it < 96 * 16; it += NGW) p0_mod_item(kargs()->in[1], kargs()->in[2], kargs()->in[3], MODP, it, lane);
    }
    GSYNC_CG();
    for (int i = bx * NTHREADS + tid; i < 16 * INW; i += G * NTHREADS) { float s = 0.f;
#pragma unroll
        for (int ks = 0; ks < 16; ++ks) s += MODP[(size_t)ks * 16 * INW + i];
        MOD[i] = s; }
    GSYNC();
    ln_pass<0>(kargs()->in[0], nullptr, HB, nullptr, nullptr, MOD, 0, D, gw, NGW, lane);
    GSYNC();
    {
        pg8::Gemm g{HB, WinT, D, D, D}; pg8::StaticOrder S; S.init(M, INW, G, bx);
        pg8::Epi<pg8::EP_PROJ> E{}; E.O = PROJ; E.ldo = INW; E.qscale = attn_body::C2;
        pg8::gemm_phase<pg8::Epi<pg8::EP_PROJ>, pg8::StaticOrder, true, true>(L, g, S, E);
    }
    GSYNC();
    {
        if (bx < 64) {
            ssm_item(kargs(), (bx * 8 + wave) >> 3, (bx * 8 + wave) & 7, L + wave * 16384, lane);
            __syncthreads();
        }
        unsigned* qctr = (unsigned*)(ws + WS_CTL) + CW_QUEUE;
        volatile LAS unsigned* qw = (volatile LAS unsigned*)(L + MISC_OFF) + 16;
        const int xcc = (int)(xb_xcc_id() & 7u);
        for (int s = 0; s < 8; ++s) {
            const int xq = (xcc + s) & 7;
            for (;;) {
                if (tid == 0) qw[0] = __hip_atomic_fetch_add(qctr + 64 * xq, 1u, __ATOMIC_RELAXED, __HIP_MEMORY_SCOPE_AGENT);
                __syncthreads();
                const int idx = __builtin_amdgcn_readfirstlane((int)qw[0]);
                __syncthreads();
                if (idx >= 1024) break;
                const int gp = idx >> 6, within = idx & 63, qb = 15 - (within >> 2), sub = within & 3, vh = sub & 1;
                const int gidx = xq + 8 * (2 * gp + (sub >> 1)), b = gidx >> 4, hm = gidx & 15;
                attn_body::attn_unit<8>(b, hm, 2 * (hm >> 1) + vh, 2 * hm + vh, qb, (const attn_body::bf16*)(PROJ + 1024), (const attn_body::bf16*)(PROJ + 2048), (const attn_body::bf16*)(PROJ + 3072), (attn_body::bf16*)OB, (char*)lds);
            }
        }
    }
    GSYNC();
    {
        float lam;
        { const float v1 = kargs()->in[15][lane] * kargs()->in[16][lane], v2 = kargs()->in[17][lane] * kargs()->in[18][lane];
          lam = expf(wave_sum(v1)) - expf(wave_sum(v2)) + LAMBDA_INIT; }
        yatt_pass(OB, PROJ, kargs()->in[19], lam, gw, NGW, lane);
        pg8::Gemm g{HB, WgluT, D, D, D}; pg8::StaticOrder S; S.init(M, D, G, bx);
        pg8::Epi<pg8::EP_GLU> E{}; E.O = PROJ; E.ldo = INW; E.X1 = HB; E.ldx1 = D; E.bias = kargs()->in[14];
        pg8::gemm_phase<pg8::Epi<pg8::EP_GLU>, pg8::StaticOrder, true, true>(L, g, S, E);
    }
    GSYNC();
    {
        pg8::Gemm g{PROJ, WbsT, INW, D, D}; pg8::StaticOrder S; S.init(M, D, G, bx);
        pg8::Epi<pg8::EP_BS> E{}; E.O = PROJ + 2048; E.ldo = INW; E.X1 = PROJ + 4096; E.ldx1 = INW;
        pg8::gemm_phase<pg8::Epi<pg8::EP_BS>, pg8::StaticOrder, true, true>(L, g, S, E);
    }
    {
        pg8::Gemm g{PROJ + 1024, WbaT, INW, D, D}; pg8::StaticOrder S; S.init(M, D, G, bx);
        pg8::Epi<pg8::EP_BA> E{}; E.O = PROJ + 3072; E.ldo = INW; E.X1 = PROJ + 5120; E.ldx1 = INW; E.X2 = PROJ + 2048; E.ldx2 = INW;
        pg8::gemm_phase<pg8::Epi<pg8::EP_BA>, pg8::StaticOrder, true, true>(L, g, S, E);
    }
    GSYNC();
    {
        pg8::Gemm g{PROJ + 3072, WoutT, INW, D, D}; pg8::StaticOrder S; S.init(M, D, G, bx);
        pg8::Epi<pg8::EP_OUT> E{}; E.F = OUT; E.R = kargs()->in[0]; E.gate = MOD + 2 * D; E.alpha = DN_ALPHA;
        pg8::gemm_phase<pg8::Epi<pg8::EP_OUT>, pg8::StaticOrder, true, true>(L, g, S, E);
    }
    GSYNC();
    ln_pass<1>(OUT, OUT, HB, kargs()->in[23], kargs()->in[24], MOD, 3 * D, 4 * D, gw, NGW, lane);
    GSYNC();
    bf16* GB = PROJ; bf16* SB0 = (bf16*)(ws + WS_PROJ + 416 * MiB); bf16* SB1 = (bf16*)(ws + WS_PROJ + 432 * MiB); bf16* SB2 = (bf16*)(ws + WS_PROJ + 448 * MiB);
    {
        pg8::Gemm g{HB, WupT, D, D, D}; pg8::StaticOrder S; S.init(M, 2 * FF, G, bx);
        pg8::Epi<pg8::EP_UPC> E{}; E.O = GB; E.ldo = FF; E.S0 = SB0; E.S1 = SB1; E.S2 = SB2; E.cw = kargs()->in[26]; E.cb = kargs()->in[27];
        pg8::gemm_phase<pg8::Epi<pg8::EP_UPC>, pg8::StaticOrder, true, true>(L, g, S, E);
    }
    GSYNC();
    for (int it = bx * NTHREADS + tid; it < (M / 64) * 2 * (FF / 8); it += G * NTHREADS) convfix_item(GB, SB0, SB1, SB2, kargs()->in[26], kargs()->in[27], it);
    GSYNC();
    {
        pg8::Gemm g{GB, WdownT, FF, FF, FF}; pg8::StaticOrder S; S.init(M, D, G, bx);
        pg8::Epi<pg8::EP_DOWN> E{}; E.F = OUT; E.R = OUT; E.gate = MOD + 5 * D; E.alpha = DN_ALPHA;
        pg8::gemm_phase<pg8::Epi<pg8::EP_DOWN>, pg8::StaticOrder, true, true>(L, g, S, E);
    }
    GSYNC();
    ln_pass<2>(OUT, OUT, nullptr, kargs()->in[29], kargs()->in[30], nullptr, 0, 0, gw, NGW, lane);
}

extern "C" void kernel_launch(void* const* d_in, const int* in_sizes, int n_in, void* d_out, int out_size, void* d_ws, size_t ws_size, hipStream_t stream) {
    static int grid = 0;
    if (grid == 0) {
        if (n_in != 31 || in_sizes[0] != M * D || out_size != M * D || ws_size < WS_END) { fprintf(stderr, "kernel_launch: unexpected shapes (n_in %d, in0 %d, out %d, ws %zu); nothing launched\n", n_in, n_in > 0 ? in_sizes[0] : -1, out_size, ws_size); grid = -1; return; }
        int dev = 0, cus = 0, per_cu = 0;
        if (hipGetDevice(&dev) != hipSuccess || hipDeviceGetAttribute(&cus, hipDeviceAttributeMultiprocessorCount, dev) != hipSuccess) { grid = -1; return; }
        if (hipFuncSetAttribute((const void*)mk_fwd, hipFuncAttributeMaxDynamicSharedMemorySize, LDS_BYTES) != hipSuccess) { fprintf(stderr, "kernel_launch: hipFuncSetAttribute failed\n"); grid = -1; return; }
        if (hipOccupancyMaxActiveBlocksPerMultiprocessor(&per_cu, (const void*)mk_fwd, NTHREADS, LDS_BYTES) != hipSuccess || per_cu < 1) { fprintf(stderr, "kernel_launch: occupancy query says %d\n", per_cu); per_cu = 1; }
        (void)hipGetLastError();
        grid = cus * per_cu;
    }
    if (grid < 0) return;
    if (hipMemsetAsync((char*)d_ws + WS_CTL, 0, CTL_ZERO_BYTES, stream) != hipSuccess) { fprintf(stderr, "kernel_launch: memset failed\n"); return; }
    Args a{};
    for (int i = 0; i < 31; ++i) a.in[i] = (const float*)d_in[i];
    a.out = (float*)d_out; a.ws = (unsigned char*)d_ws;
    void* kargs[] = {&a};
    hipError_t e = hipLaunchCooperativeKernel((const void*)mk_fwd, dim3(grid), dim3(NTHREADS), kargs, LDS_BYTES, stream);
    if (e != hipSuccess) fprintf(stderr, "kernel_launch: cooperative launch failed: %s (grid %d)\n", hipGetErrorString(e), grid);
}
```

Measured before the change: 4.739 ms.

## Compute full 128-wide V head per attention unit, halving QK^T recomputation

Each differential-attention work unit now computes the output for the whole 128-dim V head (four accumulators) instead of a 64-dim half, so the QK^T scores and softmax for a (q-map, head) pair are computed once rather than twice. The V DMA and LDS slots are doubled, wait counts are adjusted, and the work queue shrinks from 1024 to 512 units. The max subtraction moves from the MFMA accumulator seed (negm) to an explicit subtract after QK^T. Separately, opaque-register wrappers are added to lane/tid arguments in several phases. This raises register and LDS pressure per unit and halves the number of units available for load balancing.

```diff
diff --git a/kernel.hip b/kernel.hip
--- a/kernel.hip
+++ b/kernel.hip
@@ -298,7 +298,7 @@
 }
 
 constexpr int NSLOT=3, SLOTB=8192;
-constexpr int LDS_K=0, LDS_V=NSLOT*SLOTB, LDS_WS=2*NSLOT*SLOTB, LDS_OST=LDS_WS+NW*64*4, LDS_BYTES=LDS_OST+NW*4096;
+constexpr int LDS_K=0, LDS_V=NSLOT*SLOTB, LDS_WS=LDS_V+NSLOT*2*SLOTB, LDS_OST=LDS_WS+NW*64*4, LDS_BYTES=LDS_OST+NW*4096;
 constexpr float C2=0.125f*1.4426950408889634f;
 __device__ __forceinline__ void glds16(const void*gsrc,unsigned lds_dst){unsigned keep;
   asm volatile("s_mov_b32 %0, m0\n\ts_mov_b32 m0, %2\n\ts_nop 0\n\tglobal_load_lds_dwordx4 %1, off\n\ts_mov_b32 m0, %0":"=&s"(keep):"v"(gsrc),"s"(lds_dst):"memory");}
@@ -339,7 +339,7 @@
 }
 __device__ __forceinline__ void pv(f32x16*o,int vb,bf16x8 pa0,bf16x8 pa1,bf16x8 pa2,bf16x8 pa3){
   #pragma unroll
-  for(int d0=0;d0<2;++d0){s16x4 lo[4],hi[4];
+  for(int d0=0;d0<4;++d0){s16x4 lo[4],hi[4];
     #pragma unroll
     for(int ks=0;ks<4;++ks){
       asm volatile("ds_read_b64_tr_b16 %0,%1 offset:%c2":"=&v"(lo[ks]):"v"(vb),"i"(d0*4096+ks*1024):"memory");
@@ -368,7 +368,7 @@
   const bf16*vsrc=Vh+(long)(16*(wid&3)+(lane>>2))*DM+(wid>>2)*32+(lane&3)*8;
   const unsigned kdst=lds0+LDS_K+wid*1024, vdst=lds0+LDS_V+wid*1024;
   #define DMA_K(t,slot) glds16(ksrc+(long)(t)*KVBLK*DM,(unsigned)__builtin_amdgcn_readfirstlane(kdst+(slot)))
-  #define DMA_V(t,slot) glds16(vsrc+(long)(t)*KVBLK*DM,(unsigned)__builtin_amdgcn_readfirstlane(vdst+(slot)))
+  #define DMA_V(t,slot) do{ glds16(vsrc+(long)(t)*KVBLK*DM,(unsigned)__builtin_amdgcn_readfirstlane(vdst+2*(slot))); glds16(vsrc+64+(long)(t)*KVBLK*DM,(unsigned)__builtin_amdgcn_readfirstlane(vdst+2*(slot)+8192)); }while(0)
   const int vb0=(int)(lds0+LDS_V)+((lane>>4)&1)*32+(lane&3)*8+(4*hi+((lane&15)>>2))*64;
   const char*Kbase=shm+LDS_K; bf16x8 kf[8];
   const lds_cptr shm3=(lds_cptr)shm; const lds_cptr kp0=shm3+LDS_K+hi*1024+r32*16; const lds_cptr vp0=shm3+LDS_V+((lane>>4)&1)*32+(lane&3)*8+(4*hi+((lane&15)>>2))*64;
@@ -377,22 +377,22 @@
   bf16x8 qr[4];
   #pragma unroll
   for(int d0=0;d0<4;++d0)qr[d0]=*reinterpret_cast<const bf16x8*>(&Qw[(long)r32*DM+d0*16+hi*8]);
-  float mhat=0.f,l_reg=0.f;f32x16 o[2];o[0]=f32x16{};o[1]=f32x16{};f32x16 negm=f32x16{};asm volatile("":"+v"(negm));
+  float mhat=0.f,l_reg=0.f;f32x16 o[4];o[0]=f32x16{};o[1]=f32x16{};o[2]=f32x16{};o[3]=f32x16{};const f32x16 negm=f32x16{};
   const int qrel=wid*QBLK+r32;
   #define CMASK(P0,P1,t) do{int jb_=(t)-(NT-4); if(jb_>=0)cmask(P0,P1,jb_,qrel,hi);}while(0)
   bool resc=false;
   #define START(P0,P1) do{ const float rm=rowmax(P0,P1); resc=false; \
     { const float dl=rm; mhat=fadd_s(mhat,dl); \
       _Pragma("unroll") for(int r=0;r<16;++r){P0[r]=fsub_s(P0[r],dl);P1[r]=fsub_s(P1[r],dl);} \
-      _Pragma("unroll") for(int r=0;r<16;++r)negm[r]=-mhat; asm volatile("":"+v"(negm)); } \
+      } \
     _Pragma("unroll") for(int r=0;r<16;++r)P0[r]=__builtin_amdgcn_exp2f(P0[r]); }while(0)
   #define RESC() do{ if(resc){ asm volatile("s_waitcnt lgkmcnt(0)":::"memory"); \
-      _Pragma("unroll") for(int d_=0;d_<2;++d_) _Pragma("unroll") for(int r=0;r<16;++r)o[d_][r]*=wsf[crow(r,hi)]; } }while(0)
+      _Pragma("unroll") for(int d_=0;d_<4;++d_) _Pragma("unroll") for(int r=0;r<16;++r)o[d_][r]*=wsf[crow(r,hi)]; } }while(0)
   f32x16 pA0,pA1,pB0,pB1;
   int sl_prev=0,sl_cur=0,sl_next=SLOTB;
   #define ROT() do{sl_prev=sl_cur;sl_cur=sl_next;sl_next=(sl_next==(NSLOT-1)*SLOTB)?0:sl_next+SLOTB;}while(0)
   DMA_K(2,2*SLOTB);
-  WAIT_BAR(3);
+  WAIT_BAR(4);
   qkt(pA0,pA1,Kbase,qr,negm,r32,hi);asm volatile("s_nop 15\n\ts_nop 7":"+v"(pA0),"+v"(pA1));CMASK(pA0,pA1,0);
   START(pA0,pA1);
   _Pragma("unroll") for(int r=0;r<16;++r)pA1[r]=__builtin_amdgcn_exp2f(pA1[r]);
@@ -400,7 +400,7 @@
   DMA_K(3,0);DMA_V(1,SLOTB);
   ROT();
   kload8(kf,kp0+sl_cur);
-  WAIT_BAR(2);
+  WAIT_BAR(3);
   s16x4 vlo[8],vhi[8]; u32x4 pw0,pw1,pw2,pw3;
   #define PKW(P,B) cvtpk_s(P[B],P[B+1])
   #define PAF(k) __builtin_bit_cast(bf16x8,pw##k)
@@ -410,10 +410,12 @@
   #define GAPA(MF,A0,A1,A2,A3,W0,W1,PW) do{ MF; sacc+=A0; sacc+=A1; sacc+=A2; sacc+=A3; PIN(sacc); W0; W1; PIN(PW); SBAR(); }while(0)
   #define EX(v) __builtin_amdgcn_exp2f(v)
   #define GAPB(MF,X,B) do{ MF; X[B]=EX(X[B]); X[B+1]=EX(X[B+1]); X[B+2]=EX(X[B+2]); X[B+3]=EX(X[B+3]); PIN(X); SBAR(); }while(0)
+  #define GAPB2(MF,X,B) do{ MF; X[B]=EX(X[B]); X[B+1]=EX(X[B+1]); PIN(X); SBAR(); }while(0)
+  #define VRD2(i) do{ vlo[i]=vtr(vp_+(8192+((i)>>2)*4096+((i)&3)*1024)); vhi[i]=vtr(vp_+(8192+((i)>>2)*4096+((i)&3)*1024+512)); }while(0)
   #define VRD(i) do{ vlo[i]=vtr(vp_+(((i)>>2)*4096+((i)&3)*1024)); vhi[i]=vtr(vp_+(((i)>>2)*4096+((i)&3)*1024+512)); }while(0)
   #define KRD(G,j) do{ if(G){ kload2(kf,kp0+sl_next,j); SBAR(); } }while(0)
   #define STEP(C0,C1,P0,P1,t,GK,GV,GL) do{ SBAR(); \
-    const lds_cptr vp_=vp0+sl_prev; \
+    const lds_cptr vp_=vp0+2*sl_prev; \
     VRD(0); SBAR(); float sacc=(P0[0]+P0[1]); \
     GAPA(C0=__builtin_amdgcn_mfma_f32_32x32x16_bf16(kf[0],qr[0],negm,0,0,0), P0[2],P0[3],P0[4],P0[5],     pw0[0]=PKW(P0,0), pw0[1]=PKW(P0,2), pw0); \
     VRD(4); SBAR(); GAPA(C1=__builtin_amdgcn_mfma_f32_32x32x16_bf16(kf[1],qr[0],negm,0,0,0), P0[6],P0[7],P0[8],P0[9],     pw0[2]=PKW(P0,4), pw0[3]=PKW(P0,6), pw0); \
@@ -425,6 +427,7 @@
     VRD(7); SBAR(); GAPA(C1=__builtin_amdgcn_mfma_f32_32x32x16_bf16(kf[7],qr[3],C1,0,0,0),   P1[14],P1[15],0.f,0.f,       pw3[2]=PKW(P1,12),pw3[3]=PKW(P1,14), pw3); \
     l_reg+=sacc; \
     if(GK){DMA_K((t)+3,sl_cur);} if(GV){DMA_V((t)+1,sl_next);} \
+    _Pragma("unroll") for(int r=0;r<16;++r){C0[r]-=mhat;C1[r]-=mhat;} \
     CMASK(C0,C1,t); \
     { float a=MX3(C0[0],C0[1],C1[0]),b=MX3(C0[2],C0[3],C1[1]); a=MX3(a,C1[2],C1[3]); \
       _Pragma("unroll") for(int r=4;r<16;r+=4){a=MX3(a,C0[r],C0[r+1]);b=MX3(b,C0[r+2],C0[r+3]);a=MX3(a,C1[r],C1[r+1]);b=MX3(b,C1[r+2],C1[r+3]);} \
@@ -432,28 +435,35 @@
       resc=false; \
       if(__builtin_expect(__any(rm>(float)THRL),0)){ const float dl=__builtin_fmaxf(rm,0.f); mhat+=dl; \
         _Pragma("unroll") for(int r=0;r<16;++r){C0[r]-=dl;C1[r]-=dl;} \
-        _Pragma("unroll") for(int r=0;r<16;++r)negm[r]=-mhat; asm volatile("":"+v"(negm)); \
         const float f=__builtin_amdgcn_exp2f(-dl); l_reg*=f; if(hi==0)wsf[r32]=f; resc=true; } } \
     SBAR(); \
-    GAPB(o[0]=__builtin_amdgcn_mfma_f32_32x32x16_bf16(PAF(0),VFR(0),o[0],0,0,0), C0,0); \
-    GAPB(o[1]=__builtin_amdgcn_mfma_f32_32x32x16_bf16(PAF(0),VFR(4),o[1],0,0,0), C0,4); \
-    KRD(GL,0); GAPB(o[0]=__builtin_amdgcn_mfma_f32_32x32x16_bf16(PAF(1),VFR(1),o[0],0,0,0), C0,8); \
-    KRD(GL,1); GAPB(o[1]=__builtin_amdgcn_mfma_f32_32x32x16_bf16(PAF(1),VFR(5),o[1],0,0,0), C0,12); \
-    KRD(GL,2); GAPB(o[0]=__builtin_amdgcn_mfma_f32_32x32x16_bf16(PAF(2),VFR(2),o[0],0,0,0), C1,0); \
-    KRD(GL,3); GAPB(o[1]=__builtin_amdgcn_mfma_f32_32x32x16_bf16(PAF(2),VFR(6),o[1],0,0,0), C1,4); \
-    GAPB(o[0]=__builtin_amdgcn_mfma_f32_32x32x16_bf16(PAF(3),VFR(3),o[0],0,0,0), C1,8); \
-    GAPB(o[1]=__builtin_amdgcn_mfma_f32_32x32x16_bf16(PAF(3),VFR(7),o[1],0,0,0), C1,12); \
+    GAPB2(o[0]=__builtin_amdgcn_mfma_f32_32x32x16_bf16(PAF(0),VFR(0),o[0],0,0,0), C0,0); VRD2(0); SBAR(); \
+    GAPB2(o[1]=__builtin_amdgcn_mfma_f32_32x32x16_bf16(PAF(0),VFR(4),o[1],0,0,0), C0,2); VRD2(4); SBAR(); \
+    KRD(GL,0); GAPB2(o[0]=__builtin_amdgcn_mfma_f32_32x32x16_bf16(PAF(1),VFR(1),o[0],0,0,0), C0,4); VRD2(1); SBAR(); \
+    KRD(GL,1); GAPB2(o[1]=__builtin_amdgcn_mfma_f32_32x32x16_bf16(PAF(1),VFR(5),o[1],0,0,0), C0,6); VRD2(5); SBAR(); \
+    KRD(GL,2); GAPB2(o[0]=__builtin_amdgcn_mfma_f32_32x32x16_bf16(PAF(2),VFR(2),o[0],0,0,0), C0,8); VRD2(2); SBAR(); \
+    KRD(GL,3); GAPB2(o[1]=__builtin_amdgcn_mfma_f32_32x32x16_bf16(PAF(2),VFR(6),o[1],0,0,0), C0,10); VRD2(6); SBAR(); \
+    GAPB2(o[0]=__builtin_amdgcn_mfma_f32_32x32x16_bf16(PAF(3),VFR(3),o[0],0,0,0), C0,12); VRD2(3); SBAR(); \
+    GAPB2(o[1]=__builtin_amdgcn_mfma_f32_32x32x16_bf16(PAF(3),VFR(7),o[1],0,0,0), C0,14); VRD2(7); SBAR(); \
+    GAPB2(o[2]=__builtin_amdgcn_mfma_f32_32x32x16_bf16(PAF(0),VFR(0),o[2],0,0,0), C1,0); \
+    GAPB2(o[3]=__builtin_amdgcn_mfma_f32_32x32x16_bf16(PAF(0),VFR(4),o[3],0,0,0), C1,2); \
+    GAPB2(o[2]=__builtin_amdgcn_mfma_f32_32x32x16_bf16(PAF(1),VFR(1),o[2],0,0,0), C1,4); \
+    GAPB2(o[3]=__builtin_amdgcn_mfma_f32_32x32x16_bf16(PAF(1),VFR(5),o[3],0,0,0), C1,6); \
+    GAPB2(o[2]=__builtin_amdgcn_mfma_f32_32x32x16_bf16(PAF(2),VFR(2),o[2],0,0,0), C1,8); \
+    GAPB2(o[3]=__builtin_amdgcn_mfma_f32_32x32x16_bf16(PAF(2),VFR(6),o[3],0,0,0), C1,10); \
+    GAPB2(o[2]=__builtin_amdgcn_mfma_f32_32x32x16_bf16(PAF(3),VFR(3),o[2],0,0,0), C1,12); \
+    GAPB2(o[3]=__builtin_amdgcn_mfma_f32_32x32x16_bf16(PAF(3),VFR(7),o[3],0,0,0), C1,14); \
     }while(0)
   int t=1;
   #undef CMASK
   #define CMASK(P0,P1,t) do{}while(0)
   for(;t+5<NT;t+=2){
-    STEP(pB0,pB1,pA0,pA1,t,true,true,true);     WAIT_BAR(2); RESC(); ROT();
-    STEP(pA0,pA1,pB0,pB1,t+1,true,true,true);   WAIT_BAR(2); RESC(); ROT();
+    STEP(pB0,pB1,pA0,pA1,t,true,true,true);     WAIT_BAR(3); RESC(); ROT();
+    STEP(pA0,pA1,pB0,pB1,t+1,true,true,true);   WAIT_BAR(3); RESC(); ROT();
   }
   #undef CMASK
   #define CMASK(P0,P1,t) do{int jb_=(t)-(NT-4); if(jb_>=0)cmask(P0,P1,jb_,qrel,hi);}while(0)
-  #define ENDW(tt) do{ if((tt)+3<NT){WAIT_BAR(2);} else if((tt)+2<NT){WAIT_BAR(1);} else {WAIT_BAR(0);} }while(0)
+  #define ENDW(tt) do{ if((tt)+3<NT){WAIT_BAR(3);} else if((tt)+2<NT){WAIT_BAR(2);} else {WAIT_BAR(0);} }while(0)
   for(;t+1<NT;t+=2){
     STEP(pB0,pB1,pA0,pA1,t,(t+3<NT),(t+1<NT),(t+1<NT));       ENDW(t);   RESC(); ROT();
     STEP(pA0,pA1,pB0,pB1,t+1,(t+4<NT),(t+2<NT),(t+2<NT));     ENDW(t+1); RESC(); ROT();
@@ -461,7 +471,7 @@
   STEP(pB0,pB1,pA0,pA1,NT-1,false,false,false); RESC();
   { float sacc=pB0[0]+pB0[1]; _Pragma("unroll") for(int r=2;r<16;++r)sacc+=pB0[r]; _Pragma("unroll") for(int r=0;r<16;++r)sacc+=pB1[r]; l_reg+=sacc;
     pw0=(u32x4){PKW(pB0,0),PKW(pB0,2),PKW(pB0,4),PKW(pB0,6)};pw1=(u32x4){PKW(pB0,8),PKW(pB0,10),PKW(pB0,12),PKW(pB0,14)};pw2=(u32x4){PKW(pB1,0),PKW(pB1,2),PKW(pB1,4),PKW(pB1,6)};pw3=(u32x4){PKW(pB1,8),PKW(pB1,10),PKW(pB1,12),PKW(pB1,14)};
-    SBAR(); pv(o,vb0+sl_cur,PAF(0),PAF(1),PAF(2),PAF(3)); }
+    SBAR(); pv(o,vb0+2*sl_cur,PAF(0),PAF(1),PAF(2),PAF(3)); }
   #undef PKW
   #undef PAF
   #undef VFR
@@ -471,6 +481,8 @@
   #undef GAPB
   #undef EX
   #undef VRD
+  #undef VRD2
+  #undef GAPB2
   #undef KRD
   #undef STEP
   #undef ENDW
@@ -482,12 +494,15 @@
   bf16*Ow=O+(rowbase+q0+wid*QBLK)*OP+os*D;
   { bf16*stg=(bf16*)(shm+LDS_OST)+wid*2048;
     #pragma unroll
+    for(int hh=0;hh<2;++hh){
+    #pragma unroll
     for(int r=0;r<16;++r){const int orow=crow(r,hi);
       #pragma unroll
-      for(int d0=0;d0<2;++d0)stg[orow*64+d0*32+r32]=__float2bfloat16(o[d0][r]*rli[r]);}
+      for(int d0=0;d0<2;++d0)stg[orow*64+d0*32+r32]=__float2bfloat16(o[2*hh+d0][r]*rli[r]);}
     asm volatile("s_waitcnt lgkmcnt(0)":::"memory");
     #pragma unroll
-    for(int i=0;i<4;++i){const int row=i*8+(lane>>3),ch=lane&7; const u32x4 v=*(const u32x4*)(stg+row*64+ch*8); ATTN_STORE16(Ow+(long)row*OP+ch*8,v);} }
+    for(int i=0;i<4;++i){const int row=i*8+(lane>>3),ch=lane&7; const u32x4 v=*(const u32x4*)(stg+row*64+ch*8); ATTN_STORE16(Ow+(long)row*OP+hh*64+ch*8,v);}
+    asm volatile("s_waitcnt lgkmcnt(0)":::"memory"); } }
   asm volatile("s_waitcnt lgkmcnt(0)\n\ts_barrier":::"memory");
   #undef DMA_K
   #undef DMA_V
@@ -873,6 +888,7 @@
     bf16* PROJ = (bf16*)(ws + WS_PROJ); bf16* HB = (bf16*)(ws + WS_HB);
     float* MODP = (float*)(ws + WS_MODP); float* MOD = (float*)(ws + WS_MOD);
     float* OUT = kargs()->out; bf16* OB = (bf16*)kargs()->out;
+#define LND(x) ({ int l_ = (x); asm volatile("" : "+v"(l_)); l_; })
 #define GSYNC_CG() do { __builtin_amdgcn_fence(__ATOMIC_RELEASE, "agent"); grid.sync(); __builtin_amdgcn_fence(__ATOMIC_ACQUIRE, "agent"); } while (0)
 #define GSYNC() xcd_barrier(bar)
     for (int u = tid; u < (LDS_BYTES - LDSCTL_OFF) / 4; u += NTHREADS) ((LAS unsigned*)(L + LDSCTL_OFF))[u] = 0u;
@@ -885,23 +901,23 @@
         constexpr int NITEMS = I_IN + 4 * I_SQ + I_UP + I_DN;
         for (int it = gw; it < NITEMS; it += NGW) {
             int r = it;
-            if (r < I_IN) { p0_transpose_item(kargs()->in[4], D, INW, WinT, scr, r, lane); continue; } r -= I_IN;
-            if (r < I_SQ) { p0_transpose_item(kargs()->in[13], D, D, WgluT, scr, r, lane); continue; } r -= I_SQ;
-            if (r < I_SQ) { p0_transpose_item(kargs()->in[20], D, D, WbsT, scr, r, lane); continue; } r -= I_SQ;
-            if (r < I_SQ) { p0_transpose_item(kargs()->in[21], D, D, WbaT, scr, r, lane); continue; } r -= I_SQ;
-            if (r < I_SQ) { p0_transpose_item(kargs()->in[22], D, D, WoutT, scr, r, lane); continue; } r -= I_SQ;
-            if (r < I_UP) { p0_transpose_item<true>(kargs()->in[25], D, 2 * FF, WupT, scr, r, lane); continue; } r -= I_UP;
-            p0_transpose_item(kargs()->in[28], FF, D, WdownT, scr, r, lane);
+            if (r < I_IN) { p0_transpose_item(kargs()->in[4], D, INW, WinT, scr, r, LND(lane)); continue; } r -= I_IN;
+            if (r < I_SQ) { p0_transpose_item(kargs()->in[13], D, D, WgluT, scr, r, LND(lane)); continue; } r -= I_SQ;
+            if (r < I_SQ) { p0_transpose_item(kargs()->in[20], D, D, WbsT, scr, r, LND(lane)); continue; } r -= I_SQ;
+            if (r < I_SQ) { p0_transpose_item(kargs()->in[21], D, D, WbaT, scr, r, LND(lane)); continue; } r -= I_SQ;
+            if (r < I_SQ) { p0_transpose_item(kargs()->in[22], D, D, WoutT, scr, r, LND(lane)); continue; } r -= I_SQ;
+            if (r < I_UP) { p0_transpose_item<true>(kargs()->in[25], D, 2 * FF, WupT, scr, r, LND(lane)); continue; } r -= I_UP;
+            p0_transpose_item(kargs()->in[28], FF, D, WdownT, scr, r, LND(lane));
         }
-        for (int it = gw; it < 96 * 16; it += NGW) p0_mod_item(kargs()->in[1], kargs()->in[2], kargs()->in[3], MODP, it, lane);
+        for (int it = gw; it < 96 * 16; it += NGW) p0_mod_item(kargs()->in[1], kargs()->in[2], kargs()->in[3], MODP, it, LND(lane));
     }
     GSYNC_CG();
-    for (int i = bx * NTHREADS + tid; i < 16 * INW; i += G * NTHREADS) { float s = 0.f;
+    for (int i = bx * NTHREADS + LND(tid); i < 16 * INW; i += G * NTHREADS) { float s = 0.f;
 #pragma unroll
         for (int ks = 0; ks < 16; ++ks) s += MODP[(size_t)ks * 16 * INW + i];
         MOD[i] = s; }
     GSYNC();
-    ln_pass<0>(kargs()->in[0], nullptr, HB, nullptr, nullptr, MOD, 0, D, gw, NGW, lane);
+    ln_pass<0>(kargs()->in[0], nullptr, HB, nullptr, nullptr, MOD, 0, D, gw, NGW, LND(lane));
     GSYNC();
     {
         pg8::Gemm g{HB, WinT, D, D, D}; pg8::StaticOrder S; S.init(M, INW, G, bx);
@@ -911,7 +927,7 @@
     GSYNC();
     {
         if (bx < 64) {
-            ssm_item(kargs(), (bx * 8 + wave) >> 3, (bx * 8 + wave) & 7, L + wave * 16384, lane);
+            ssm_item(kargs(), (bx * 8 + wave) >> 3, (bx * 8 + wave) & 7, L + wave * 16384, LND(lane));
             __syncthreads();
         }
         unsigned* qctr = (unsigned*)(ws + WS_CTL) + CW_QUEUE;
@@ -924,10 +940,10 @@
                 __syncthreads();
                 const int idx = __builtin_amdgcn_readfirstlane((int)qw[0]);
                 __syncthreads();
-                if (idx >= 1024) break;
-                const int gp = idx >> 6, within = idx & 63, qb = 15 - (within >> 2), sub = within & 3, vh = sub & 1;
-                const int gidx = xq + 8 * (2 * gp + (sub >> 1)), b = gidx >> 4, hm = gidx & 15;
-                attn_body::attn_unit<8>(b, hm, 2 * (hm >> 1) + vh, 2 * hm + vh, qb, (const attn_body::bf16*)(PROJ + 1024), (const attn_body::bf16*)(PROJ + 2048), (const attn_body::bf16*)(PROJ + 3072), (attn_body::bf16*)OB, (char*)lds);
+                if (idx >= 512) break;
+                const int jj = idx >> 5, within = idx & 31, qb = 15 - (within >> 1), map = within & 1;
+                const int hg = xq + 8 * jj, b = hg >> 3, head = hg & 7, hm = 2 * head + map;
+                attn_body::attn_unit<8>(b, hm, 2 * head, 2 * hm, qb, (const attn_body::bf16*)(PROJ + 1024), (const attn_body::bf16*)(PROJ + 2048), (const attn_body::bf16*)(PROJ + 3072), (attn_body::bf16*)OB, (char*)lds);
             }
         }
     }
@@ -936,7 +952,7 @@
         float lam;
         { const float v1 = kargs()->in[15][lane] * kargs()->in[16][lane], v2 = kargs()->in[17][lane] * kargs()->in[18][lane];
           lam = expf(wave_sum(v1)) - expf(wave_sum(v2)) + LAMBDA_INIT; }
-        yatt_pass(OB, PROJ, kargs()->in[19], lam, gw, NGW, lane);
+        yatt_pass(OB, PROJ, kargs()->in[19], lam, gw, NGW, LND(lane));
         pg8::Gemm g{HB, WgluT, D, D, D}; pg8::StaticOrder S; S.init(M, D, G, bx);
         pg8::Epi<pg8::EP_GLU> E{}; E.O = PROJ; E.ldo = INW; E.X1 = HB; E.ldx1 = D; E.bias = kargs()->in[14];
         pg8::gemm_phase<pg8::Epi<pg8::EP_GLU>, pg8::StaticOrder, true, true>(L, g, S, E);
@@ -959,7 +975,7 @@
         pg8::gemm_phase<pg8::Epi<pg8::EP_OUT>, pg8::StaticOrder, true, true>(L, g, S, E);
     }
     GSYNC();
-    ln_pass<1>(OUT, OUT, HB, kargs()->in[23], kargs()->in[24], MOD, 3 * D, 4 * D, gw, NGW, lane);
+    ln_pass<1>(OUT, OUT, HB, kargs()->in[23], kargs()->in[24], MOD, 3 * D, 4 * D, gw, NGW, LND(lane));
     GSYNC();
     bf16* GB = PROJ; bf16* SB0 = (bf16*)(ws + WS_PROJ + 416 * MiB); bf16* SB1 = (bf16*)(ws + WS_PROJ + 432 * MiB); bf16* SB2 = (bf16*)(ws + WS_PROJ + 448 * MiB);
     {
@@ -968,7 +984,7 @@
         pg8::gemm_phase<pg8::Epi<pg8::EP_UPC>, pg8::StaticOrder, true, true>(L, g, S, E);
     }
     GSYNC();
-    for (int it = bx * NTHREADS + tid; it < (M / 64) * 2 * (FF / 8); it += G * NTHREADS) convfix_item(GB, SB0, SB1, SB2, kargs()->in[26], kargs()->in[27], it);
+    for (int it = bx * NTHREADS + LND(tid); it < (M / 64) * 2 * (FF / 8); it += G * NTHREADS) convfix_item(GB, SB0, SB1, SB2, kargs()->in[26], kargs()->in[27], it);
     GSYNC();
     {
         pg8::Gemm g{GB, WdownT, FF, FF, FF}; pg8::StaticOrder S; S.init(M, D, G, bx);
@@ -976,7 +992,7 @@
         pg8::gemm_phase<pg8::Epi<pg8::EP_DOWN>, pg8::StaticOrder, true, true>(L, g, S, E);
     }
     GSYNC();
-    ln_pass<2>(OUT, OUT, nullptr, kargs()->in[29], kargs()->in[30], nullptr, 0, 0, gw, NGW, lane);
+    ln_pass<2>(OUT, OUT, nullptr, kargs()->in[29], kargs()->in[30], nullptr, 0, 0, gw, NGW, LND(lane));
 }
 
 extern "C" void kernel_launch(void* const* d_in, const int* in_sizes, int n_in, void* d_out, int out_size, void* d_ws, size_t ws_size, hipStream_t stream) {
```

Measured after the change: 4.326 ms. -8.7%, faster.
